# Kernel tuning notes

Hardware: AMD Instinct MI355X
Metric: run time of the kernel (lower is better)

## Reference

```python
"""Two layers of a hybrid causal decoder trunk.

Layer 0 (even): pre-RMSNorm -> ONE combined input projection whose columns are
partitioned between multi-head latent attention (MLA, low-rank compressed q and
kv, decoupled rotary key, QK-norm) and stick-breaking attention (no softmax, no
positions, strictly causal). Head outputs are concatenated -> ONE output
projection -> residual add. Then pre-RMSNorm -> SwiGLU FFN -> residual add.
Layer 1 (odd): pre-RMSNorm -> ONE combined projection for forgetting attention
(FoX: softmax attention with a cumulative log-forget-gate bias, QK-norm, no
rotary) -> output projection -> residual; pre-RMSNorm -> SwiGLU -> residual.

Inputs: x (BATCH, SEQ, D_MODEL) float32, positions (BATCH, SEQ) int32, weights.
Output: (BATCH, SEQ, D_MODEL).
"""
import jax, jax.numpy as jnp
from jax import lax
import numpy as np

D_MODEL = 1024
BATCH = 4
SEQ = 4096
DEPTH = 2

BLOCK_Q = 128
EPS = 1e-6
NEG_INF = -1e30
ROPE_THETA = 10000.0

MLA_HEADS = 8
MLA_Q_RANK = 256
MLA_KV_RANK = 128
MLA_NOPE = 64
MLA_ROPE = 32
MLA_QK = MLA_NOPE + MLA_ROPE
MLA_V = 64
SB_HEADS = 8
SB_DIM = 64
SB_WIDTH = SB_HEADS * SB_DIM
FOX_HEADS = 16
FOX_DIM = 64
FOX_WIDTH = FOX_HEADS * FOX_DIM
D_FF = ((8 * D_MODEL // 3 + 255) // 256) * 256

EVEN_IN = MLA_Q_RANK + MLA_KV_RANK + MLA_ROPE + 3 * SB_WIDTH
EVEN_OUT = MLA_HEADS * MLA_V + SB_WIDTH
ODD_IN = 3 * FOX_WIDTH + FOX_HEADS
ODD_OUT = FOX_WIDTH


def rms_norm(x, g):
    xf = x.astype(jnp.float32)
    y = xf * lax.rsqrt(jnp.mean(xf * xf, axis=-1, keepdims=True) + EPS)
    return (y * g.astype(jnp.float32)).astype(x.dtype)


def split_last(x, sizes):
    return jnp.split(x, [int(v) for v in np.cumsum(sizes)[:-1]], axis=-1)


def heads_first(x):
    return x.transpose(0, 2, 1, 3)


def merge_heads(x):
    b, h, s, d = x.shape
    return x.transpose(0, 2, 1, 3).reshape(b, s, h * d)


def rope_tail(x, positions):
    nope, r = x[..., :-MLA_ROPE], x[..., -MLA_ROPE:]
    half = MLA_ROPE // 2
    inv_freq = ROPE_THETA ** (-jnp.arange(half, dtype=jnp.float32) / half)
    ang = positions.astype(jnp.float32)[..., None] * inv_freq
    cos, sin = jnp.cos(ang)[:, :, None, :], jnp.sin(ang)[:, :, None, :]
    r1, r2 = r[..., :half].astype(jnp.float32), r[..., half:].astype(jnp.float32)
    rot = jnp.concatenate([r1 * cos - r2 * sin, r2 * cos + r1 * sin], axis=-1)
    return jnp.concatenate([nope, rot.astype(x.dtype)], axis=-1)


def sweep_query_blocks(block_fn, q):
    b, h, s, _ = q.shape
    out = lax.map(block_fn, jnp.arange(s // BLOCK_Q))
    nb, _, _, bq, dv = out.shape
    return out.transpose(1, 2, 0, 3, 4).reshape(b, h, nb * bq, dv)


def causal_softmax_attention(q, k, v, scale, decay=None):
    s = k.shape[2]
    k_idx = jnp.arange(s)

    def block(i):
        start = i * BLOCK_Q
        qb = lax.dynamic_slice_in_dim(q, start, BLOCK_Q, axis=2)
        logits = jnp.einsum('bhqd,bhkd->bhqk', qb, k).astype(jnp.float32) * scale
        if decay is not None:
            cq = lax.dynamic_slice_in_dim(decay, start, BLOCK_Q, axis=2)
            logits = logits + cq[..., :, None] - decay[..., None, :]
        q_idx = start + jnp.arange(BLOCK_Q)
        mask = k_idx[None, :] <= q_idx[:, None]
        p = jax.nn.softmax(jnp.where(mask, logits, NEG_INF), axis=-1)
        return jnp.einsum('bhqk,bhkd->bhqd', p.astype(v.dtype), v)

    return sweep_query_blocks(block, q)


def stick_breaking_attention(q, k, v):
    s = k.shape[2]
    scale = q.shape[-1] ** -0.5
    k_idx = jnp.arange(s)

    def block(i):
        start = i * BLOCK_Q
        qb = lax.dynamic_slice_in_dim(q, start, BLOCK_Q, axis=2)
        z = jnp.einsum('bhqd,bhkd->bhqk', qb, k).astype(jnp.float32) * scale
        q_idx = start + jnp.arange(BLOCK_Q)
        mask = k_idx[None, :] < q_idx[:, None]
        log_beta = jax.nn.log_sigmoid(z)
        log_1m_beta = jnp.where(mask, jax.nn.log_sigmoid(-z), 0.0)
        suffix = lax.cumsum(log_1m_beta, axis=3, reverse=True) - log_1m_beta
        a = jnp.where(mask, jnp.exp(log_beta + suffix), 0.0)
        return jnp.einsum('bhqk,bhkd->bhqd', a.astype(v.dtype), v)

    return sweep_query_blocks(block, q)


def even_mixer(h, positions, w_in, q_a_norm, w_q_up, kv_a_norm, w_kv_up, q_norm, k_norm, w_o):
    b, s, _ = h.shape
    proj = h @ w_in
    cq, ckv, k_rope, sb_qkv = split_last(proj, [MLA_Q_RANK, MLA_KV_RANK, MLA_ROPE, 3 * SB_WIDTH])
    q = (rms_norm(cq, q_a_norm) @ w_q_up).reshape(b, s, MLA_HEADS, MLA_QK)
    kv = (rms_norm(ckv, kv_a_norm) @ w_kv_up).reshape(b, s, MLA_HEADS, MLA_NOPE + MLA_V)
    k_nope, v = kv[..., :MLA_NOPE], kv[..., MLA_NOPE:]
    k_rope = jnp.broadcast_to(k_rope[:, :, None, :], (b, s, MLA_HEADS, MLA_ROPE))
    k = jnp.concatenate([k_nope, k_rope], axis=-1)
    q = rope_tail(rms_norm(q, q_norm), positions)
    k = rope_tail(rms_norm(k, k_norm), positions)
    mla = causal_softmax_attention(heads_first(q), heads_first(k), heads_first(v), MLA_QK ** -0.5)
    sq, sk, sv = [heads_first(t.reshape(b, s, SB_HEADS, SB_DIM)) for t in jnp.split(sb_qkv, 3, axis=-1)]
    sb = stick_breaking_attention(sq, sk, sv)
    o = jnp.concatenate([merge_heads(mla), merge_heads(sb)], axis=-1)
    return o @ w_o


def odd_mixer(h, w_in, f_bias, q_norm, k_norm, w_o):
    b, s, _ = h.shape
    proj = h @ w_in
    q, k, v, f_logit = split_last(proj, [FOX_WIDTH, FOX_WIDTH, FOX_WIDTH, FOX_HEADS])
    q = rms_norm(q.reshape(b, s, FOX_HEADS, FOX_DIM), q_norm)
    k = rms_norm(k.reshape(b, s, FOX_HEADS, FOX_DIM), k_norm)
    v = v.reshape(b, s, FOX_HEADS, FOX_DIM)
    log_f = jax.nn.log_sigmoid(f_logit.astype(jnp.float32) + f_bias.astype(jnp.float32))
    decay = lax.cumsum(log_f, axis=1).transpose(0, 2, 1)
    o = causal_softmax_attention(heads_first(q), heads_first(k), heads_first(v), FOX_DIM ** -0.5, decay)
    return merge_heads(o) @ w_o


def swiglu(h, w_gate, w_up, w_down):
    return (jax.nn.silu(h @ w_gate) * (h @ w_up)) @ w_down


def setup_inputs(seed: int = 0) -> dict:
    key = jax.random.key(seed)
    ks = iter(jax.random.split(key, 32))

    def dense(shape):
        return jax.random.normal(next(ks), shape, jnp.float32) * shape[0] ** -0.5

    def gain(n):
        return 1.0 + 0.1 * jax.random.normal(next(ks), (n,), jnp.float32)

    x = jax.random.normal(next(ks), (BATCH, SEQ, D_MODEL), jnp.float32)
    offsets = jax.random.randint(next(ks), (BATCH, 1), 0, SEQ, dtype=jnp.int32)
    positions = (offsets + jnp.arange(SEQ, dtype=jnp.int32)[None, :]).astype(jnp.int32)
    return {
        'x': x,
        'positions': positions,
        'l0_attn_norm': gain(D_MODEL),
        'l0_w_in': dense((D_MODEL, EVEN_IN)),
        'l0_mla_q_a_norm': gain(MLA_Q_RANK),
        'l0_mla_w_q_up': dense((MLA_Q_RANK, MLA_HEADS * MLA_QK)),
        'l0_mla_kv_a_norm': gain(MLA_KV_RANK),
        'l0_mla_w_kv_up': dense((MLA_KV_RANK, MLA_HEADS * (MLA_NOPE + MLA_V))),
        'l0_mla_q_norm': gain(MLA_QK),
        'l0_mla_k_norm': gain(MLA_QK),
        'l0_w_o': dense((EVEN_OUT, D_MODEL)),
        'l0_ffn_norm': gain(D_MODEL),
        'l0_w_gate': dense((D_MODEL, D_FF)),
        'l0_w_up': dense((D_MODEL, D_FF)),
        'l0_w_down': dense((D_FF, D_MODEL)),
        'l1_attn_norm': gain(D_MODEL),
        'l1_w_in': dense((D_MODEL, ODD_IN)),
        'l1_fox_f_bias': 3.0 + 0.5 * jax.random.normal(next(ks), (FOX_HEADS,), jnp.float32),
        'l1_fox_q_norm': gain(FOX_DIM),
        'l1_fox_k_norm': gain(FOX_DIM),
        'l1_w_o': dense((ODD_OUT, D_MODEL)),
        'l1_ffn_norm': gain(D_MODEL),
        'l1_w_gate': dense((D_MODEL, D_FF)),
        'l1_w_up': dense((D_MODEL, D_FF)),
        'l1_w_down': dense((D_FF, D_MODEL)),
    }


def reference(x, positions,
              l0_attn_norm, l0_w_in, l0_mla_q_a_norm, l0_mla_w_q_up, l0_mla_kv_a_norm,
              l0_mla_w_kv_up, l0_mla_q_norm, l0_mla_k_norm, l0_w_o,
              l0_ffn_norm, l0_w_gate, l0_w_up, l0_w_down,
              l1_attn_norm, l1_w_in, l1_fox_f_bias, l1_fox_q_norm, l1_fox_k_norm, l1_w_o,
              l1_ffn_norm, l1_w_gate, l1_w_up, l1_w_down):
    mixer_params = (
        (l0_attn_norm, l0_w_in, l0_mla_q_a_norm, l0_mla_w_q_up, l0_mla_kv_a_norm,
         l0_mla_w_kv_up, l0_mla_q_norm, l0_mla_k_norm, l0_w_o),
        (l1_attn_norm, l1_w_in, l1_fox_f_bias, l1_fox_q_norm, l1_fox_k_norm, l1_w_o),
    )
    ffn_params = (
        (l0_ffn_norm, l0_w_gate, l0_w_up, l0_w_down),
        (l1_ffn_norm, l1_w_gate, l1_w_up, l1_w_down),
    )
    for layer in range(DEPTH):
        norm_g, *mp = mixer_params[layer]
        h = rms_norm(x, norm_g)
        if layer % 2 == 0:
            x = x + even_mixer(h, positions, *mp)
        else:
            x = x + odd_mixer(h, *mp)
        f_norm, w_gate, w_up, w_down = ffn_params[layer]
        x = x + swiglu(rms_norm(x, f_norm), w_gate, w_up, w_down)
    return x
```

## Files before the change

kernel.hip:

```cpp
#include <hip/hip_runtime.h>
#include <cstdio>
#include <cstdint>
#include <cmath>

#ifndef MK_N_LAUNCHES
#define MK_N_LAUNCHES 1
#endif

namespace pg8 {
#define PG8_LAS __attribute__((address_space(3)))
typedef unsigned short bf16_t;
typedef short bf16x8 __attribute__((ext_vector_type(8)));
typedef float f32x4 __attribute__((ext_vector_type(4)));
typedef unsigned u32x4 __attribute__((ext_vector_type(4)));
typedef unsigned u32x2 __attribute__((ext_vector_type(2)));
constexpr int BM = 256, BK = 64, HALF = 128, HTB = HALF * BK * 2, STAGE_BYTES = 8 * HTB, NXCD = 8, WGM = 8;
#ifndef MK_WT
#define MK_WT 0
#endif
__device__ __forceinline__ void st16(void* p, u32x4 v) {
#if MK_WT
    asm volatile("global_store_dwordx4 %0, %1, off sc1\n\ts_nop 1" :: "v"(p), "v"(v) : "memory");
#else
    *(u32x4*)p = v;
#endif
}
__device__ __forceinline__ void st8(void* p, u32x2 v) {
#if MK_WT
    asm volatile("global_store_dwordx2 %0, %1, off sc1\n\ts_nop 1" :: "v"(p), "v"(v) : "memory");
#else
    *(u32x2*)p = v;
#endif
}

__host__ __device__ __forceinline__ int lds_byte(int r, int c) { const int st = (r >> 4) * 2 + (c >> 5), rr = r & 15, cc = c & 31, ob = rr * 64 + cc * 2; return st * 1024 + (ob ^ (((ob >> 9) & 1) << 5)); }
__host__ __device__ __forceinline__ void stage_rc(int b, int& R, int& C) { const int st = b / 1024, sb = b % 1024, swz = sb ^ (((sb >> 9) & 1) << 5); R = (st >> 1) * 16 + swz / 64; C = (st & 1) * 32 + (swz % 64) / 2; }
__host__ __device__ __forceinline__ int perm32(int rho) { const int n = rho >> 4, i = rho & 15; return 8 * (i >> 2) + 4 * n + (i & 3); }

struct Unit { int pm, pn, half; };
struct Gemm { const bf16_t* A; const bf16_t* Bt; int M, N, K, lda, split_pn, split_off; };

struct StaticOrder {
    int nM, nN, nwg, G, c;
    __host__ __device__ void init(int M, int N, int G_, int c_) { nM = M / BM; nN = N / BM; nwg = nM * nN; G = G_; c = c_; }
    __host__ __device__ bool next(int i, Unit& u) const {
        const long L = (long)i * G + c; if (L >= nwg) return false;
        int wgid = (int)L; { const int q = nwg / NXCD, r = nwg % NXCD, xcd = wgid % NXCD, off = wgid / NXCD; wgid = (xcd < r ? xcd * (q + 1) : r * (q + 1) + (xcd - r) * q) + off; }
        const int nig = WGM * nN, gid = wgid / nig, fm = gid * WGM, gsz = (nM - fm) < WGM ? (nM - fm) : WGM;
        u.pm = fm + ((wgid % nig) % gsz); u.pn = (wgid % nig) / gsz; u.half = 0; return true;
    }
};
struct HalfTailOrder : StaticOrder {
    __host__ __device__ bool next(int i, Unit& u) const {
        const int nfull = nwg / G;
        if (nwg - nfull * G != G / 2 || (G % 16) != 0) return StaticOrder::next(i, u);
        if (i < nfull) return StaticOrder::next(i, u);
        if (i > nfull) return false;
        const int k = c / NXCD, cc = (c % NXCD) + NXCD * (k >> 1);
        StaticOrder t = *this; t.c = cc; t.next(nfull, u); u.half = 1 + (k & 1); return true;
    }
};

__device__ __forceinline__ unsigned cvt_pk_bf16(float lo, float hi) { unsigned r; asm volatile("v_cvt_pk_bf16_f32 %0, %1, %2" : "=v"(r) : "v"(lo), "v"(hi)); return r; }
__device__ __forceinline__ float dot4(f32x4 v) { return (v[0] * v[0] + v[1] * v[1]) + (v[2] * v[2] + v[3] * v[3]); }
__device__ __forceinline__ float rs16(const float* ssq, int row, float invD) {
    const f32x4* p = (const f32x4*)(ssq + (size_t)row * 16); const f32x4 a = p[0], b = p[1], c = p[2], d = p[3];
    const float s = (((a[0] + a[1]) + (a[2] + a[3])) + ((b[0] + b[1]) + (b[2] + b[3]))) + (((c[0] + c[1]) + (c[2] + c[3])) + ((d[0] + d[1]) + (d[2] + d[3])));
    return __builtin_amdgcn_rsqf(s * invD + 1e-6f);
}
__device__ __forceinline__ float rs4(const float* ssq, int row, float invD) {
    const f32x4 a = *(const f32x4*)(ssq + (size_t)row * 4); return __builtin_amdgcn_rsqf(((a[0] + a[1]) + (a[2] + a[3])) * invD + 1e-6f);
}
__device__ __forceinline__ void rs8(const float* ssq, int row0, float invD, float (&rs)[8]) {
    f32x4 a[8];
#pragma unroll
    for (int i = 0; i < 8; ++i) a[i] = *(const f32x4*)(ssq + (size_t)(row0 + (i >> 2) * HALF + (i & 3) * 16) * 4);
#pragma unroll
    for (int i = 0; i < 8; ++i) rs[i] = __builtin_amdgcn_rsqf(((a[i][0] + a[i][1]) + (a[i][2] + a[i][3])) * invD + 1e-6f);
}
constexpr int SSQ_LDS_OFF = 131072 + 4096, SSQ_LDS_BYTES = 4096;
__device__ __forceinline__ void rs8_lds(const PG8_LAS unsigned char* ss, int rl0, float invD, float (&rs)[8]) {
    f32x4 a[8];
#pragma unroll
    for (int i = 0; i < 8; ++i) a[i] = *(const PG8_LAS f32x4*)(ss + (rl0 + (i >> 2) * HALF + (i & 3) * 16) * 16);
#pragma unroll
    for (int i = 0; i < 8; ++i) rs[i] = __builtin_amdgcn_rsqf(((a[i][0] + a[i][1]) + (a[i][2] + a[i][3])) * invD + 1e-6f);
}
__device__ __forceinline__ void rs4_lds(const PG8_LAS unsigned char* ss, int rl0, float invD, float (&rs)[4]) {
    f32x4 a[4];
#pragma unroll
    for (int i = 0; i < 4; ++i) a[i] = *(const PG8_LAS f32x4*)(ss + (rl0 + i * 16) * 16);
#pragma unroll
    for (int i = 0; i < 4; ++i) rs[i] = __builtin_amdgcn_rsqf(((a[i][0] + a[i][1]) + (a[i][2] + a[i][3])) * invD + 1e-6f);
}
template <int N> __device__ __forceinline__ void wait_v() { asm volatile("s_waitcnt vmcnt(%0)" :: "n"(N) : "memory"); }
constexpr int GAIN_LDS_OFF = SSQ_LDS_OFF + 2 * SSQ_LDS_BYTES;
__device__ __forceinline__ u32x4 pack8(f32x4 v0, f32x4 v1) { u32x4 w; w.x = cvt_pk_bf16(v0[0], v0[1]); w.y = cvt_pk_bf16(v0[2], v0[3]); w.z = cvt_pk_bf16(v1[0], v1[1]); w.w = cvt_pk_bf16(v1[2], v1[3]); return w; }
__device__ __forceinline__ size_t vimg_off(int bh, int s, int d) { return ((size_t)bh * 64 + (s >> 6)) * 4096 + (size_t)(((d >> 5) * 4 + ((s & 63) >> 4)) * 512 + (s & 15) * 32 + (d & 31)); }

struct EpiProj0 {
    static constexpr bool PERM = true, AFTER_DRAIN = false, SSQ_LDS = true, SPLIT = false;
    static constexpr int S0 = 0, S1 = 16;
    __device__ __forceinline__ const float* ssq_src(const Unit&) const { return ssqx; }
    bf16_t* O; bf16_t* SBK; bf16_t* SBV; const float* ssqx; float* ssq_cq; float* ssq_ckv; float* ssq_kr;
    __device__ __forceinline__ void init_lds(PG8_LAS unsigned char*, int) const {}
    __device__ __forceinline__ void wait_half0(const Unit& u, int wc) const { if (u.pn < 6) wait_v<6 + 8>(); else if (u.pn == 6 || wc != 0) wait_v<6 + 12>(); else wait_v<6 + 16>(); }
    template <int ai>
    __device__ __forceinline__ void half(const f32x4 (&acc)[2][2][4][2], const Unit& u, int wr, int wc, int fr_, int fq_, const PG8_LAS unsigned char* ss) const {
        int fr = fr_, fq = fq_; asm volatile("" : "+v"(fr), "+v"(fq));
        const int row0 = u.pm * BM + wr * 64 + fr, col0 = u.pn * BM + wc * 32 + 8 * fq;
        float rsv[4]; rs4_lds(ss, ai * HALF + wr * 64 + fr, 1.0f / 1024.0f, rsv);
#pragma unroll
            for (int m = 0; m < 4; ++m) {
                const int row = row0 + ai * HALF + m * 16; const float rs = rsv[m];
                float part[2];
#pragma unroll
                for (int bj = 0; bj < 2; ++bj) { const f32x4 v0 = acc[ai][bj][m][0] * rs, v1 = acc[ai][bj][m][1] * rs; part[bj] = dot4(v0) + dot4(v1);
                    if (u.pn == 2 || u.pn == 3) { const int cc = (u.pn - 2) * 256 + bj * HALF + wc * 32 + 8 * fq, hd = cc >> 6, ch = (cc & 63) >> 3;
                        st16(SBK + ((size_t)((row >> 12) * 8 + hd) * 64 + ((row & 4095) >> 6)) * 4096 + (size_t)ch * 512 + (size_t)(row & 63) * 8, pack8(v0, v1)); }
                    else if (u.pn == 4 || u.pn == 5) { const int cc = (u.pn - 4) * 256 + bj * HALF + wc * 32 + 8 * fq;
                        st16(SBV + vimg_off((row >> 12) * 8 + (cc >> 6), row & 4095, cc & 63), pack8(v0, v1)); }
                    else st16(O + (size_t)row * 2048 + col0 + bj * HALF, pack8(v0, v1)); }
                if (u.pn == 6 || u.pn == 7) { float p = (u.pn == 6) ? part[0] + part[1] : part[0]; p += __shfl_xor(p, 16); p += __shfl_xor(p, 32);
                    if (fq == 0) ((u.pn == 6) ? ssq_cq : ssq_ckv)[(size_t)row * 4 + wc] = p;
                    if (u.pn == 7 && wc == 0) { float p1 = part[1]; p1 += __shfl_xor(p1, 16); p1 += __shfl_xor(p1, 32); if (fq == 0) ssq_kr[row] = p1; } }
            }
    }
};
struct EpiUp {
    static constexpr bool PERM = true, AFTER_DRAIN = false, SSQ_LDS = true, SPLIT = false;
    static constexpr int S0 = 0, S1 = 16;
    __device__ __forceinline__ const float* ssq_src(const Unit& u) const { return u.pn < 3 ? ssq_cq : ssq_ckv; }
    bf16_t* Q; bf16_t* KM; bf16_t* V; const float* ssq_cq; const float* ssq_ckv; const float* ssq_kr; const bf16_t* PROJ0; const float* RT; const float* kn;
    __device__ __forceinline__ void init_lds(PG8_LAS unsigned char*, int) const {}
    __device__ __forceinline__ void wait_half0(const Unit& u, int) const { if (u.pn == 3 || u.pn == 4) wait_v<6>(); else wait_v<6 + 8>(); }
    template <int AI>
    __device__ __forceinline__ void half(const f32x4 (&acc)[2][2][4][2], const Unit& u, int wr, int wc, int fr_, int fq_, const PG8_LAS unsigned char* ss) const {
        int fr = fr_, fq = fq_; asm volatile("" : "+v"(fr), "+v"(fq));
        const int row0 = u.pm * BM + wr * 64 + fr;
        if (u.pn == 3 || u.pn == 4) {
          if constexpr (AI == 1) {
            const int head = 4 * (u.pn - 3) + wc;
            float rsv[8]; rs8_lds(ss, wr * 64 + fr, 1.0f / 128.0f, rsv);
            f32x4 gk[2][2];
#pragma unroll
            for (int bj = 0; bj < 2; ++bj) { gk[bj][0] = *(const f32x4*)(kn + 32 * bj + 8 * fq); gk[bj][1] = *(const f32x4*)(kn + 32 * bj + 8 * fq + 4); }
            const f32x4 gr1 = *(const f32x4*)(kn + 64 + 4 * fq), gr2 = *(const f32x4*)(kn + 80 + 4 * fq);
#pragma unroll
            for (int aim = 0; aim < 4; ++aim) { const int ai = aim >> 1;
                float kr[4]; u32x2 k1[4], k2[4]; f32x4 cs[4], sn[4];
#pragma unroll
                for (int m = (aim & 1) * 2; m < (aim & 1) * 2 + 2; ++m) { const int row = row0 + ai * HALF + m * 16;
                    kr[m] = ssq_kr[row];
                    k1[m] = *(const u32x2*)(PROJ0 + (size_t)row * 2048 + 1920 + 4 * fq); k2[m] = *(const u32x2*)(PROJ0 + (size_t)row * 2048 + 1936 + 4 * fq);
                    cs[m] = *(const f32x4*)(RT + (size_t)row * 32 + 4 * fq); sn[m] = *(const f32x4*)(RT + (size_t)row * 32 + 16 + 4 * fq); }
#pragma unroll
                for (int m = (aim & 1) * 2; m < (aim & 1) * 2 + 2; ++m) {
                    const int row = row0 + ai * HALF + m * 16; const float rs = rsv[ai * 4 + m];
                    float ss = (dot4(acc[ai][0][m][0]) + dot4(acc[ai][0][m][1])) + (dot4(acc[ai][1][m][0]) + dot4(acc[ai][1][m][1]));
                    ss += __shfl_xor(ss, 16); ss += __shfl_xor(ss, 32);
                    const float hr = __builtin_amdgcn_rsqf((ss * rs * rs + kr[m]) * (1.0f / 96.0f) + 1e-6f), f = hr * rs;
                    bf16_t* kd = KM + ((size_t)((row >> 12) * 8 + head) * 64 + ((row & 4095) >> 6)) * 6144 + (size_t)(row & 63) * 8;
#pragma unroll
                    for (int bj = 0; bj < 2; ++bj) st16(kd + (size_t)(4 * bj + fq) * 512, pack8(acc[ai][bj][m][0] * (gk[bj][0] * f), acc[ai][bj][m][1] * (gk[bj][1] * f)));
                    const f32x4 g1 = gr1 * hr, g2 = gr2 * hr; const u32x2 a1 = k1[m], a2 = k2[m];
                    const f32x4 r1 = (f32x4){__builtin_bit_cast(float, a1.x << 16), __builtin_bit_cast(float, a1.x & 0xffff0000u), __builtin_bit_cast(float, a1.y << 16), __builtin_bit_cast(float, a1.y & 0xffff0000u)} * g1;
                    const f32x4 r2 = (f32x4){__builtin_bit_cast(float, a2.x << 16), __builtin_bit_cast(float, a2.x & 0xffff0000u), __builtin_bit_cast(float, a2.y << 16), __builtin_bit_cast(float, a2.y & 0xffff0000u)} * g2;
                    const f32x4 o1 = r1 * cs[m] - r2 * sn[m], o2 = r2 * cs[m] + r1 * sn[m];
                    u32x2 w1, w2; w1.x = cvt_pk_bf16(o1[0], o1[1]); w1.y = cvt_pk_bf16(o1[2], o1[3]); w2.x = cvt_pk_bf16(o2[0], o2[1]); w2.y = cvt_pk_bf16(o2[2], o2[3]);
                    st8(kd + (size_t)(8 + (fq >> 1)) * 512 + (fq & 1) * 4, w1); st8(kd + (size_t)(10 + (fq >> 1)) * 512 + (fq & 1) * 4, w2);
                }
            }
          }
        } else {
            constexpr int ai = AI;
            const bool isq = u.pn < 3; const int colt = isq ? u.pn * 256 : (u.pn - 5) * 256;
            const int col0 = colt + wc * 32 + 8 * fq;
            float rsv[4]; rs4_lds(ss, ai * HALF + wr * 64 + fr, isq ? 1.0f / 256.0f : 1.0f / 128.0f, rsv);
#pragma unroll
                for (int m = 0; m < 4; ++m) {
                    const int row = row0 + ai * HALF + m * 16; const float rs = rsv[m];
#pragma unroll
                    for (int bj = 0; bj < 2; ++bj) { const int c = col0 + bj * HALF;
                        st16(isq ? Q + (size_t)row * 768 + c : V + vimg_off((row >> 12) * 8 + (c >> 6), row & 4095, c & 63), pack8(acc[ai][bj][m][0] * rs, acc[ai][bj][m][1] * rs)); }
                }
        }
    }
};
template <bool BASE_BF16, bool FINAL>
struct EpiRes {
    static constexpr bool PERM = false, AFTER_DRAIN = true, SSQ_LDS = false, SPLIT = false;
    static constexpr int S0 = 0, S1 = 0;
    const void* base; float* out; bf16_t* XB; float* ssq;
    __device__ __forceinline__ void fused(const f32x4 (&acc)[2][2][4][2], const Unit& u, int wr, int wc, int fr_, int fq_, PG8_LAS unsigned char* lds, int tid) const {
        int fr = fr_, fq = fq_; asm volatile("" : "+v"(fr), "+v"(fq));
        const int row0 = u.pm * BM + wr * 64 + fr, col0 = u.pn * BM + wc * 32 + 4 * fq;
        PG8_LAS float* P = (PG8_LAS float*)lds;
#pragma unroll
        for (int ai = 0; ai < 2; ++ai) {
            f32x4 b[4][2][2];
#pragma unroll
            for (int m = 0; m < 4; ++m) { const size_t off = (size_t)(row0 + ai * HALF + m * 16) * 1024 + col0;
#pragma unroll
                for (int bj = 0; bj < 2; ++bj)
#pragma unroll
                    for (int n = 0; n < 2; ++n) {
                        if (BASE_BF16) { const u32x2 w = *(const u32x2*)((const bf16_t*)base + off + bj * HALF + n * 16);
                            b[m][bj][n] = (f32x4){__builtin_bit_cast(float, w.x << 16), __builtin_bit_cast(float, w.x & 0xffff0000u), __builtin_bit_cast(float, w.y << 16), __builtin_bit_cast(float, w.y & 0xffff0000u)}; }
                        else b[m][bj][n] = __builtin_nontemporal_load((const f32x4*)((const float*)base + off + bj * HALF + n * 16)); } }
#pragma unroll
            for (int m = 0; m < 4; ++m) { const size_t off = (size_t)(row0 + ai * HALF + m * 16) * 1024 + col0; float p = 0.f;
#pragma unroll
                for (int bj = 0; bj < 2; ++bj)
#pragma unroll
                    for (int n = 0; n < 2; ++n) { const f32x4 x = b[m][bj][n] + acc[ai][bj][m][n];
                        if (FINAL) __builtin_nontemporal_store(x, (f32x4*)(out + off + bj * HALF + n * 16));
                        else { p += dot4(x); u32x2 w; w.x = cvt_pk_bf16(x[0], x[1]); w.y = cvt_pk_bf16(x[2], x[3]); st8(XB + off + bj * HALF + n * 16, w); } }
                if (!FINAL) { p += __shfl_xor(p, 16); p += __shfl_xor(p, 32); if (fq == 0) P[(ai * HALF + wr * 64 + m * 16 + fr) * 4 + wc] = p; } }
        }
        if (!FINAL) {
            asm volatile("s_waitcnt lgkmcnt(0)" ::: "memory"); __builtin_amdgcn_s_barrier(); asm volatile("" ::: "memory");
            if (tid < 256) { const f32x4 q = *(const PG8_LAS f32x4*)(P + tid * 4); ssq[(size_t)(u.pm * BM + tid) * 4 + u.pn] = (q[0] + q[1]) + (q[2] + q[3]); }
        }
    }
};
struct EpiGU {
    static constexpr bool PERM = true, AFTER_DRAIN = false, SSQ_LDS = true, SPLIT = false;
    static constexpr int S0 = SPLIT ? 4 : 0, S1 = SPLIT ? 4 : 8;
    __device__ __forceinline__ const float* ssq_src(const Unit&) const { return ssqx; }
    bf16_t* H; const float* ssqx;
    __device__ __forceinline__ void init_lds(PG8_LAS unsigned char*, int) const {}
    __device__ __forceinline__ void wait_half0(const Unit&, int) const { wait_v<6 + 4>(); }
    template <int ai>
    __device__ __forceinline__ void half(const f32x4 (&acc)[2][2][4][2], const Unit& u, int wr, int wc, int fr_, int fq_, const PG8_LAS unsigned char* ss) const {
        if (ai == 1 && u.half != 0) return;
        int fr = fr_, fq = fq_; asm volatile("" : "+v"(fr), "+v"(fq));
        const int row0 = u.pm * BM + (u.half == 2 ? HALF : 0) + wr * 64 + fr, col0 = u.pn * 128 + wc * 32 + 8 * fq;
        float msv[4];
#pragma unroll
        for (int i = 0; i < 4; ++i) { const f32x4 a = *(const PG8_LAS f32x4*)(ss + (ai * HALF + wr * 64 + fr + i * 16) * 16); msv[i] = ((a[0] + a[1]) + (a[2] + a[3])) * (1.0f / 1024.0f) + 1e-6f; }
#pragma unroll
            for (int m = 0; m < 4; ++m) {
                const int row = row0 + ai * HALF + m * 16; const float ms = msv[m], cneg = -1.4426950408889634f * __builtin_amdgcn_rsqf(ms);
                f32x4 h[2];
#pragma unroll
                for (int n = 0; n < 2; ++n) { const f32x4 g = acc[ai][0][m][n], up = acc[ai][1][m][n]; const f32x4 a = g * cneg;
                    f32x4 t; t[0] = __builtin_amdgcn_exp2f(a[0]); t[1] = __builtin_amdgcn_exp2f(a[1]); t[2] = __builtin_amdgcn_exp2f(a[2]); t[3] = __builtin_amdgcn_exp2f(a[3]);
                    const f32x4 d = t * ms + ms;
                    f32x4 r; r[0] = __builtin_amdgcn_rcpf(d[0]); r[1] = __builtin_amdgcn_rcpf(d[1]); r[2] = __builtin_amdgcn_rcpf(d[2]); r[3] = __builtin_amdgcn_rcpf(d[3]);
                    h[n] = (g * up) * r; }
                __builtin_nontemporal_store(pack8(h[0], h[1]), (u32x4*)(H + (size_t)row * 2816 + col0));
            }
    }
};
struct EpiProj1 {
    static constexpr bool PERM = true, AFTER_DRAIN = false, SSQ_LDS = true, SPLIT = false;
    static constexpr int S0 = 0, S1 = 16;
    __device__ __forceinline__ const float* ssq_src(const Unit&) const { return ssqx; }
    bf16_t* Q; bf16_t* K; bf16_t* V; const float* ssqx; const float* qg; const float* kg; float qscale; const PG8_LAS unsigned char* gl;
    __device__ __forceinline__ void init_lds(PG8_LAS unsigned char* lds, int tid) const { if (tid < 128) ((PG8_LAS float*)(lds + GAIN_LDS_OFF))[tid] = tid < 64 ? qg[tid] * qscale : kg[tid - 64]; }
    __device__ __forceinline__ void wait_half0(const Unit&, int) const { wait_v<6 + 8>(); }
    template <int ai>
    __device__ __forceinline__ void half(const f32x4 (&acc)[2][2][4][2], const Unit& u, int wr, int wc, int fr_, int fq_, const PG8_LAS unsigned char* ss) const {
        int fr = fr_, fq = fq_; asm volatile("" : "+v"(fr), "+v"(fq));
        const int row0 = u.pm * BM + wr * 64 + fr;
        float rsv[4]; rs4_lds(ss, ai * HALF + wr * 64 + fr, 1.0f / 1024.0f, rsv);
        if (u.pn < 8) {
            const bool isq = u.pn < 4; bf16_t* dst = isq ? Q : K;
            const int head = 4 * (u.pn & 3) + wc, colh = head * 64 + 8 * fq;
            f32x4 gv[2][2];
#pragma unroll
            for (int bj = 0; bj < 2; ++bj)
#pragma unroll
                for (int n = 0; n < 2; ++n) gv[bj][n] = *(const PG8_LAS f32x4*)(gl + (isq ? 0 : 256) + (32 * bj + 8 * fq + 4 * n) * 4);
#pragma unroll
                for (int m = 0; m < 4; ++m) {
                    const int row = row0 + ai * HALF + m * 16; const float rs = rsv[m];
                    float ss2 = (dot4(acc[ai][0][m][0]) + dot4(acc[ai][0][m][1])) + (dot4(acc[ai][1][m][0]) + dot4(acc[ai][1][m][1]));
                    ss2 += __shfl_xor(ss2, 16); ss2 += __shfl_xor(ss2, 32);
                    const float f = rs * __builtin_amdgcn_rsqf(ss2 * (rs * rs) * (1.0f / 64.0f) + 1e-6f);
                    const size_t kimg = ((size_t)((row >> 12) * 16 + head) * 64 + ((row & 4095) >> 6)) * 4096 + (size_t)(row & 63) * 8;
#pragma unroll
                    for (int bj = 0; bj < 2; ++bj) st16(isq ? dst + (size_t)row * 1024 + colh + 32 * bj : dst + kimg + (size_t)(4 * bj + fq) * 512, pack8(acc[ai][bj][m][0] * (gv[bj][0] * f), acc[ai][bj][m][1] * (gv[bj][1] * f)));
                }
        } else {
            const int col0 = (u.pn - 8) * 256 + wc * 32 + 8 * fq;
#pragma unroll
                for (int m = 0; m < 4; ++m) {
                    const int row = row0 + ai * HALF + m * 16; const float rs = rsv[m];
#pragma unroll
                    for (int bj = 0; bj < 2; ++bj) { const int c = col0 + bj * HALF, hd = c >> 6, d = c & 63;
                        st16(V + vimg_off((row >> 12) * 16 + hd, row & 4095, d), pack8(acc[ai][bj][m][0] * rs, acc[ai][bj][m][1] * rs)); }
                }
        }
    }
};

__device__ __forceinline__ void stage4(const void* b0, const void* b0q, const void* b1, const void* b1q, unsigned v0, unsigned d0, unsigned d1) {
    asm volatile(""
                 "s_mov_b32 m0, %5\n\ts_nop 0\n\tglobal_load_lds_dwordx4 %0, %1\n\t"
                 "s_mov_b32 m0, %6\n\ts_nop 0\n\tglobal_load_lds_dwordx4 %0, %2\n\t"
                 "s_mov_b32 m0, %7\n\ts_nop 0\n\tglobal_load_lds_dwordx4 %0, %3\n\t"
                 "s_mov_b32 m0, %8\n\ts_nop 0\n\tglobal_load_lds_dwordx4 %0, %4"
                 :: "v"(v0), "s"(b0), "s"(b0q), "s"(b1), "s"(b1q), "s"(d0), "s"(d0 + 8192u), "s"(d1), "s"(d1 + 8192u) : "memory");
}
__device__ __forceinline__ void stage1(const void* b0, unsigned v0, unsigned d0) {
    asm volatile("s_nop 4\n\ts_mov_b32 m0, %2\n\ts_nop 0\n\tglobal_load_lds_dwordx4 %0, %1" :: "v"(v0), "s"(b0), "s"(d0) : "memory");
}
template <class Epi, class Sched, bool ALIGN_EPI>
__device__ __forceinline__ void gemm_phase(PG8_LAS unsigned char* lds, const Gemm g, const Sched& S, const Epi& E) {
    const int tid = threadIdx.x, wid = __builtin_amdgcn_readfirstlane(tid >> 6), lane = tid & 63, wr = wid >> 2, wc = wid & 3, fr = lane & 15, fq = lane >> 4;
    const int K = g.K, nt = K / BK, lda = g.lda;
    unsigned voffA, voffB;
    { int R, C; stage_rc(tid * 16, R, C); const int Rb = Epi::PERM ? ((R & ~31) + perm32(R & 31)) : R;
        voffA = (unsigned)(R * lda + C) * 2u; voffB = (unsigned)(Rb * K + C) * 2u; }
    const size_t qvoffA = (size_t)64 * lda * 2, qvoffB = (size_t)64 * K * 2;
    const size_t kstep = (size_t)(BK * 2);
    const size_t hstepA = (size_t)HALF * lda * 2, hstepB = (size_t)HALF * K * 2;
    const size_t tstepA = 2 * hstepA, tstepB = 2 * hstepB;
    const unsigned ldsw = (unsigned)wid * 1024u, ldsu = (unsigned)(size_t)lds;
    const int aoff = lds_byte(wr * 64 + fr, fq * 8), boff = lds_byte(wc * 32 + fr, fq * 8);
#define PG8_ABASE(u) ((const char*)g.A + ((u).pn >= g.split_pn ? (size_t)g.split_off * 2 : (size_t)0) + (size_t)(u).pm * tstepA + ((u).half == 2 ? hstepA : (size_t)0))
#define PG8_BBASE(u) ((const char*)g.Bt + (size_t)(u).pn * tstepB)
#define PG8_SA(b, h) (((b) * 2 + (h)) * HTB)
#define PG8_SB(b, h) ((4 + (b) * 2 + (h)) * HTB)
#define PG8_STAGE(bufoff, gbase, voff) do { _Pragma("unroll") for (int _i = 0; _i < 2; ++_i) \
        __builtin_amdgcn_global_load_lds((const unsigned*)((const char*)(gbase) + (voff)[_i]), (PG8_LAS unsigned*)(lds + (bufoff) + ldsw + _i * 8192), 16, 0, 0); } while (0)
#define PG8_STAGE2(buf0, base0, buf1, base1, voff) stage4((base0), (base0) + q##voff, (base1), (base1) + q##voff, (voff), ldsu + (buf0) + ldsw, ldsu + (buf1) + ldsw)
#define PG8_LDA(dst, b, h) do { _Pragma("unroll") for (int m = 0; m < 4; ++m) _Pragma("unroll") for (int k = 0; k < 2; ++k) dst[m][k] = *(const PG8_LAS bf16x8*)(lds + PG8_SA(b, h) + aoff + m * 2048 + k * 1024); } while (0)
#define PG8_LDB(dst, b, h) do { _Pragma("unroll") for (int n = 0; n < 2; ++n) _Pragma("unroll") for (int k = 0; k < 2; ++k) dst[n][k] = *(const PG8_LAS bf16x8*)(lds + PG8_SB(b, h) + boff + n * 2048 + k * 1024); } while (0)
#define PG8_MMA(ai, bj, At, Bt, Z) do { __builtin_amdgcn_s_setprio(1); _Pragma("unroll") for (int m = 0; m < 4; ++m) _Pragma("unroll") for (int n = 0; n < 2; ++n) { \
        f32x4 c_; if constexpr (Z) c_ = (f32x4){0.f, 0.f, 0.f, 0.f}; else c_ = acc[ai][bj][m][n];     \
        c_ = __builtin_amdgcn_mfma_f32_16x16x32_bf16(Bt[n][0], At[m][0], c_, 0, 0, 0); acc[ai][bj][m][n] = __builtin_amdgcn_mfma_f32_16x16x32_bf16(Bt[n][1], At[m][1], c_, 0, 0, 0); } \
        __builtin_amdgcn_s_setprio(0); } while (0)
#define PG8_WAIT_V(n) asm volatile("s_waitcnt vmcnt(" #n ")" ::: "memory")
#define PG8_WAIT_L(n) asm volatile("s_waitcnt lgkmcnt(" #n ")" ::: "memory")
#define PG8_BAR __builtin_amdgcn_s_barrier()
#define PG8_SCHED __builtin_amdgcn_sched_barrier(0)
    Unit cur, nxt; int ui = 0;
    if (!S.next(0, cur)) return;
    if constexpr (!Epi::AFTER_DRAIN) E.init_lds(lds, tid);
    f32x4 acc[2][2][4][2];
    bf16x8 At[4][2], B0[2][2], B1[2][2];
    const char* cA = PG8_ABASE(cur); const char* cB = PG8_BBASE(cur);
    PG8_STAGE2(PG8_SB(0, 0), cB, PG8_SB(0, 1), cB + hstepB, voffB); PG8_STAGE2(PG8_SA(0, 0), cA, PG8_SA(0, 1), cA + hstepA, voffA);
    if (wr == 1) PG8_BAR;
    PG8_WAIT_V(2); PG8_BAR;
    PG8_STAGE2(PG8_SB(1, 0), cB + kstep, PG8_SB(1, 1), cB + hstepB + kstep, voffB);
    PG8_WAIT_V(4); PG8_BAR;
#define PG8_ITER(FA, ZF, t) do { \
            const bool last = ((t) == nt - 2); \
            const char* a1 = cA + (size_t)((t) + 1) * kstep; \
            const char* a2 = last ? nA : cA + (size_t)((t) + 2) * kstep; const char* b2 = last ? nB : cB + (size_t)((t) + 2) * kstep; \
            const char* b3 = b2 + kstep; \
            PG8_LDB(B0, 0, 0); PG8_LDB(B1, 0, 1); PG8_SCHED; PG8_LDA(At, 0, 0); \
            if constexpr (FA) { wait_v<8 + 1 + Epi::S0 + Epi::S1>(); } else { PG8_STAGE2(PG8_SA(1, 0), a1, PG8_SA(1, 1), a1 + hstepA, voffA); PG8_WAIT_V(8); } \
            PG8_WAIT_L(0); PG8_BAR; PG8_MMA(0, 0, At, B0, ZF); PG8_MMA(0, 1, At, B1, ZF); PG8_BAR; PG8_SCHED; \
            PG8_LDA(At, 0, 1); PG8_STAGE2(PG8_SB(0, 0), b2, PG8_SB(0, 1), b2 + hstepB, voffB); \
            if constexpr (FA) { wait_v<6 + 1 + Epi::S1>(); } else PG8_WAIT_V(6); \
            PG8_WAIT_L(0); PG8_BAR; if (cur.half == 0) { PG8_MMA(1, 0, At, B0, ZF); PG8_MMA(1, 1, At, B1, ZF); } PG8_BAR; PG8_SCHED; \
            PG8_LDB(B0, 1, 0); PG8_LDB(B1, 1, 1); PG8_SCHED; PG8_LDA(At, 1, 0); PG8_STAGE2(PG8_SA(0, 0), a2, PG8_SA(0, 1), a2 + hstepA, voffA); \
            if constexpr (FA) { wait_v<8 + 1 + Epi::S1>(); } else PG8_WAIT_V(8); \
            PG8_WAIT_L(0); PG8_BAR; PG8_MMA(0, 0, At, B0, false); PG8_MMA(0, 1, At, B1, false); PG8_BAR; PG8_SCHED; \
            PG8_LDA(At, 1, 1); PG8_STAGE2(PG8_SB(1, 0), b3, PG8_SB(1, 1), b3 + hstepB, voffB); \
            if constexpr (Epi::SPLIT) { \
                  \
                if (last) { E.template half<0>(acc, cur, wr, wc, fr, fq, lds + SSQ_LDS_OFF + (ui & 1) * SSQ_LDS_BYTES); E.wait_half0(cur, wc); } else PG8_WAIT_V(6); \
            } else PG8_WAIT_V(6); \
            PG8_WAIT_L(0); PG8_BAR; if (cur.half == 0) { PG8_MMA(1, 0, At, B0, false); PG8_MMA(1, 1, At, B1, false); } PG8_BAR; PG8_SCHED; \
        } while (0)
#define PG8_SSQ_DMA() do { if constexpr (Epi::SSQ_LDS) {     \
            const char* sb = (const char*)(E.ssq_src(cur) + (size_t)(cur.pm * BM + (cur.half == 2 ? HALF : 0) + wc * 64) * 4); \
            unsigned l16 = threadIdx.x; asm volatile("" : "+v"(l16)); l16 = (l16 & 63u) * 16u;     \
            stage1(sb, l16, ldsu + SSQ_LDS_OFF + (ui & 1) * SSQ_LDS_BYTES + wc * 1024); } } while (0)
    constexpr bool PRE = !Epi::AFTER_DRAIN;
    bool has_next = Epi::AFTER_DRAIN ? false : S.next(1, nxt);
    const char* nA = has_next ? PG8_ABASE(nxt) : cA; const char* nB = has_next ? PG8_BBASE(nxt) : cB;
    PG8_SSQ_DMA();
    PG8_ITER(false, true, 0);
    for (;;) {
        for (int t = 2; t < nt; t += 2) PG8_ITER(false, false, t);
        if constexpr (PRE) { if (has_next) { PG8_STAGE2(PG8_SA(1, 0), nA + kstep, PG8_SA(1, 1), nA + kstep + hstepA, voffA); } }
        if constexpr (ALIGN_EPI) { if (wr == 0) PG8_BAR; }
        if constexpr (!Epi::AFTER_DRAIN) { if constexpr (!Epi::SPLIT) E.template half<0>(acc, cur, wr, wc, fr, fq, lds + SSQ_LDS_OFF + (ui & 1) * SSQ_LDS_BYTES);
                                           E.template half<1>(acc, cur, wr, wc, fr, fq, lds + SSQ_LDS_OFF + (ui & 1) * SSQ_LDS_BYTES); }
        if (!has_next) break;
        cur = nxt; cA = nA; cB = nB; ++ui;
        if constexpr (ALIGN_EPI) { if (wr == 1) PG8_BAR; }
        has_next = Epi::AFTER_DRAIN ? false : S.next(ui + 1, nxt);
        nA = has_next ? PG8_ABASE(nxt) : cA; nB = has_next ? PG8_BBASE(nxt) : cB;
        PG8_SSQ_DMA();
        if constexpr (PRE) PG8_ITER(true, true, 0); else PG8_ITER(false, true, 0);
    }
#undef PG8_ITER
#undef PG8_SSQ_DMA
    PG8_WAIT_V(0);
    if constexpr (!ALIGN_EPI) { if (wr == 0) PG8_BAR; }
    PG8_BAR;
    if constexpr (Epi::AFTER_DRAIN) E.fused(acc, cur, wr, wc, fr, fq, lds, tid);
#undef PG8_ABASE
#undef PG8_BBASE
#undef PG8_SA
#undef PG8_SB
#undef PG8_STAGE
#undef PG8_STAGE2
#undef PG8_LDA
#undef PG8_LDB
#undef PG8_MMA
#undef PG8_WAIT_V
#undef PG8_WAIT_L
#undef PG8_BAR
#undef PG8_SCHED
}
}

constexpr int NWAVES = 8;
constexpr int NB = 4, SEQ = 4096, T = NB * SEQ, D = 1024, FF = 2816;
constexpr float LOG2E = 1.4426950408889634f;
constexpr float C2_MLA = 0.10206207261596575f * LOG2E;
constexpr float C2_64 = 0.125f * LOG2E;
constexpr int NPHASE = 14;
constexpr int N_LAUNCHES = MK_N_LAUNCHES;

constexpr size_t MiB = 1u << 20;
#if defined(PROBE_PHASE)
constexpr size_t WS_CTL = 0, CTL_ZERO_BYTES = 1 * MiB;
#else
constexpr size_t WS_CTL = 0, CTL_ZERO_BYTES = 64 * 1024;
#endif
constexpr size_t WS_W0IN = 1 * MiB, WS_UP0 = 5 * MiB, WS_WO0 = 6 * MiB, WS_GU0 = 8 * MiB, WS_WD0 = 19 * MiB;
constexpr size_t WS_W1IN = 25 * MiB, WS_WO1 = 31 * MiB, WS_GU1 = 33 * MiB, WS_WD1 = 44 * MiB, WS_WF = 50 * MiB;
constexpr size_t WS_SSQX = 51 * MiB, WS_SSQC = 52 * MiB, WS_SSQKV = 52 * MiB + 512 * 1024, WS_LOGF = 53 * MiB, WS_DEC = 54 * MiB;
constexpr size_t WS_XB = 56 * MiB, WS_O = 88 * MiB, WS_R = 120 * MiB, WS_ROPE = 216 * MiB, WS_QAUG = 218 * MiB, WS_KAUG = 226 * MiB, WS_SBK = WS_R + 64 * MiB, WS_SBV = WS_R + 80 * MiB, WS_END = 234 * MiB;
constexpr size_t R_PROJ0 = WS_R, R_KNOPE = WS_R + 64 * MiB, R_H = WS_R, R_Q1 = WS_R, R_K1 = WS_R + 32 * MiB, R_V1 = WS_R + 64 * MiB;
constexpr size_t DO_QM = 0, DO_KM = 24 * MiB, DO_VM = 48 * MiB;
#if defined(PROBE_PHASE)
constexpr int CW_BAR = 4096, CW_Q10 = 32768;
#else
constexpr int CW_BAR = 4096, CW_Q10 = 12288;
#endif
constexpr int CW_LOGF = CW_Q10 + 64;

constexpr int RING_OFF = 0, RING_BYTES = 131072;
constexpr int LDSCTL_OFF = RING_BYTES, MISC_OFF = LDSCTL_OFF + 320;
constexpr int LDS_BYTES = 147456;

#define GAS __attribute__((address_space(1)))
#define LAS __attribute__((address_space(3)))
typedef unsigned short bf16;
typedef unsigned v4u __attribute__((ext_vector_type(4)));
typedef float f32x4 __attribute__((ext_vector_type(4)));
typedef GAS unsigned gu32;
#define RLX_AGENT __ATOMIC_RELAXED, __HIP_MEMORY_SCOPE_AGENT
#define LDS_WAIT() asm volatile("s_waitcnt lgkmcnt(0)" ::: "memory")
__device__ __forceinline__ unsigned f2bf(float f) { unsigned u = __builtin_bit_cast(unsigned, f); return (u + 0x7fffu + ((u >> 16) & 1u)) >> 16; }
__device__ __forceinline__ unsigned pk2(float lo, float hi) { return f2bf(lo) | (f2bf(hi) << 16); }
__device__ __forceinline__ float bflo(unsigned w) { return __builtin_bit_cast(float, w << 16); }
__device__ __forceinline__ float bfhi(unsigned w) { return __builtin_bit_cast(float, w & 0xffff0000u); }


namespace att {
using bf16x8 = __attribute__((ext_vector_type(8))) short;
using s16x4 = __attribute__((ext_vector_type(4))) short;
using f32x16 = __attribute__((ext_vector_type(16))) float;
using u32x4 = __attribute__((ext_vector_type(4))) unsigned;
typedef unsigned short bf16;
constexpr int NW = 8, QBLK = 32, QB = 256, KVBLK = 64, NSLOT = 3, VSLOTB = 8192;
#define SBAR() __builtin_amdgcn_sched_barrier(0)
__device__ __forceinline__ int crow(int r, int hi) { return (r & 3) + 8 * (r >> 2) + 4 * hi; }
template <bool STRICT> __device__ __forceinline__ void cmask(f32x16& p0, f32x16& p1, int jb, int qrel, int hi) {
    const float NEG = -INFINITY; const int kb = 64 * jb + 4 * hi + (STRICT ? 1 : 0);
#pragma unroll
    for (int r = 0; r < 16; ++r) { const int kv = kb + (r & 3) + 8 * (r >> 2); if (kv > qrel) p0[r] = NEG; if (kv + 32 > qrel) p1[r] = NEG; }
}
__device__ __forceinline__ void glds16(const void* sbase, unsigned voff, unsigned lds_dst) { unsigned keep;
    asm volatile("s_nop 4\n\ts_mov_b32 %0, m0\n\ts_mov_b32 m0, %3\n\ts_nop 0\n\tglobal_load_lds_dwordx4 %1, %2\n\ts_mov_b32 m0, %0" : "=&s"(keep) : "v"(voff), "s"(sbase), "s"(lds_dst) : "memory"); }
__device__ __forceinline__ const char* uni_ptr(const void* p) { const unsigned long long v = (unsigned long long)p; const unsigned lo = __builtin_amdgcn_readfirstlane((unsigned)v), hi = __builtin_amdgcn_readfirstlane((unsigned)(v >> 32));
    return (const char*)(((unsigned long long)hi << 32) | lo); }
typedef float f32x2_t __attribute__((ext_vector_type(2))); typedef __bf16 bf16x2_t __attribute__((ext_vector_type(2)));
__device__ __forceinline__ unsigned cvtpk_s(float lo, float hi) { f32x2_t v = {lo, hi}; bf16x2_t b = __builtin_convertvector(v, bf16x2_t); return __builtin_bit_cast(unsigned, b); }
#define WAIT_BAR(N) asm volatile("s_waitcnt vmcnt(" #N ") lgkmcnt(0)\n\ts_barrier" ::: "memory")
typedef __attribute__((address_space(3))) const char* lds_cptr;
typedef short v4i16_t __attribute__((ext_vector_type(4)));
__device__ __forceinline__ void kload2(bf16x8* kf, lds_cptr kp, int j) { kf[2 * j] = *(const __attribute__((address_space(3))) bf16x8*)(kp + j * 2048); kf[2 * j + 1] = *(const __attribute__((address_space(3))) bf16x8*)(kp + j * 2048 + 512); }
__device__ __forceinline__ s16x4 vtr(lds_cptr p) { return __builtin_bit_cast(s16x4, __builtin_amdgcn_ds_read_tr16_b64_v4i16((__attribute__((address_space(3))) v4i16_t*)p)); }
#define MF32(a, b, c) __builtin_amdgcn_mfma_f32_32x32x16_bf16(a, b, c, 0, 0, 0)
__device__ __forceinline__ void pv(f32x16* o, int vb, bf16x8 pa0, bf16x8 pa1, bf16x8 pa2, bf16x8 pa3) {
#pragma unroll
    for (int d0 = 0; d0 < 2; ++d0) { s16x4 lo[4], hi[4];
#pragma unroll
        for (int ks = 0; ks < 4; ++ks) {
            asm volatile("ds_read_b64_tr_b16 %0,%1 offset:%c2" : "=&v"(lo[ks]) : "v"(vb), "i"(d0 * 4096 + ks * 1024) : "memory");
            asm volatile("ds_read_b64_tr_b16 %0,%1 offset:%c2" : "=&v"(hi[ks]) : "v"(vb), "i"(d0 * 4096 + ks * 1024 + 512) : "memory"); }
        asm volatile("s_waitcnt lgkmcnt(0)" ::: "memory"); SBAR();
#define PK(k) (bf16x8){lo[k][0], lo[k][1], lo[k][2], lo[k][3], hi[k][0], hi[k][1], hi[k][2], hi[k][3]}
        o[d0] = MF32(pa0, PK(0), o[d0]); o[d0] = MF32(pa1, PK(1), o[d0]); o[d0] = MF32(pa2, PK(2), o[d0]); o[d0] = MF32(pa3, PK(3), o[d0]);
#undef PK
    }
}

__device__ __forceinline__ void sb_task(const bf16* Qp, const bf16* Kp, const bf16* Vp, bf16* Op, int qs, char* wlds) {
    int tid = threadIdx.x; asm volatile("" : "+v"(tid));
    const int lane = tid & 63, r32 = lane & 31, hi = lane >> 5;
    bf16x8 qr[4];
#pragma unroll
    for (int j = 0; j < 4; ++j) qr[j] = *reinterpret_cast<const bf16x8*>(Qp + (size_t)(qs + r32) * 2048 + 16 * j + 8 * hi);
    f32x16 o[2]; o[0] = f32x16{}; o[1] = f32x16{};
    float Pc = 1.0f;
    const unsigned ldsb = (unsigned)__builtin_amdgcn_readfirstlane((unsigned)(uintptr_t)wlds);
    const int vb = (int)ldsb + ((lane >> 4) & 1) * 32 + (lane & 3) * 8 + (4 * hi + ((lane & 15) >> 2)) * 64;
    const char* vbase = uni_ptr(Vp);
    for (int k0 = qs; k0 >= 0; k0 -= 32) {
        const int tk = k0 >> 6, half = (k0 >> 5) & 1;
        if (k0 == qs || half == 1) {
#pragma unroll
            for (int w = 0; w < 8; ++w) glds16(vbase + (size_t)tk * 8192 + w * 1024, (unsigned)lane * 16u, ldsb + w * 1024);
        }
        bf16x8 kf[4];
#pragma unroll
        for (int j = 0; j < 4; ++j) kf[j] = *reinterpret_cast<const bf16x8*>(Kp + (size_t)tk * 4096 + (size_t)(2 * j + hi) * 512 + (half * 32 + r32) * 8);
        f32x16 C = f32x16{};
#pragma unroll
        for (int j = 0; j < 4; ++j) C = MF32(kf[j], qr[j], C);
        if (k0 == qs) {
#pragma unroll
            for (int r = 0; r < 16; ++r) if (crow(r, hi) >= r32) C[r] = -INFINITY;
        }
        float gp[4];
#pragma unroll
        for (int g = 0; g < 4; ++g) {
            float rr[4], bb[4];
#pragma unroll
            for (int i = 0; i < 4; ++i) { const float e = __builtin_amdgcn_exp2f(fminf(C[4 * g + i], 115.0f)); rr[i] = __builtin_amdgcn_rcpf(1.0f + e); bb[i] = e * rr[i]; }
            const float s2 = rr[3], s1 = rr[3] * rr[2], s0 = s1 * rr[1]; gp[g] = s0 * rr[0];
            C[4 * g + 3] = bb[3]; C[4 * g + 2] = bb[2] * s2; C[4 * g + 1] = bb[1] * s1; C[4 * g] = bb[0] * s0;
        }
        float GP[8];
#pragma unroll
        for (int g = 0; g < 4; ++g) { auto sw = __builtin_amdgcn_permlane32_swap(__float_as_uint(gp[g]), __float_as_uint(gp[g]), false, false); GP[2 * g] = __uint_as_float(sw[0]); GP[2 * g + 1] = __uint_as_float(sw[1]); }
        float GS[8]; float gs = Pc;
#pragma unroll
        for (int G = 7; G >= 0; --G) { GS[G] = gs; gs *= GP[G]; }
        Pc = gs;
        { const unsigned sel = 0u - (unsigned)hi;
#pragma unroll
          for (int g = 0; g < 4; ++g) { const float m0 = __uint_as_float((__float_as_uint(GS[2 * g]) & ~sel) | (__float_as_uint(GS[2 * g + 1]) & sel));
#pragma unroll
              for (int i = 0; i < 4; ++i) C[4 * g + i] *= m0; } }
        const u32x4 pw0 = (u32x4){cvtpk_s(C[0], C[1]), cvtpk_s(C[2], C[3]), cvtpk_s(C[4], C[5]), cvtpk_s(C[6], C[7])};
        const u32x4 pw1 = (u32x4){cvtpk_s(C[8], C[9]), cvtpk_s(C[10], C[11]), cvtpk_s(C[12], C[13]), cvtpk_s(C[14], C[15])};
        asm volatile("s_waitcnt vmcnt(0)" ::: "memory"); SBAR();
        { const int vbh = vb + half * 2048;
#pragma unroll
          for (int d0 = 0; d0 < 2; ++d0) { s16x4 lo[2], hh[2];
#pragma unroll
              for (int ks = 0; ks < 2; ++ks) {
                  asm volatile("ds_read_b64_tr_b16 %0,%1 offset:%c2" : "=&v"(lo[ks]) : "v"(vbh), "i"(d0 * 4096 + ks * 1024) : "memory");
                  asm volatile("ds_read_b64_tr_b16 %0,%1 offset:%c2" : "=&v"(hh[ks]) : "v"(vbh), "i"(d0 * 4096 + ks * 1024 + 512) : "memory"); }
              asm volatile("s_waitcnt lgkmcnt(0)" ::: "memory"); SBAR();
              o[d0] = MF32(__builtin_bit_cast(bf16x8, pw0), ((bf16x8){lo[0][0], lo[0][1], lo[0][2], lo[0][3], hh[0][0], hh[0][1], hh[0][2], hh[0][3]}), o[d0]);
              o[d0] = MF32(__builtin_bit_cast(bf16x8, pw1), ((bf16x8){lo[1][0], lo[1][1], lo[1][2], lo[1][3], hh[1][0], hh[1][1], hh[1][2], hh[1][3]}), o[d0]); } }
        if (__all(Pc < 0x1p-134f)) break;
    }
    asm volatile("s_waitcnt vmcnt(0)" ::: "memory");
#pragma unroll
    for (int r = 0; r < 16; ++r)
#pragma unroll
        for (int d0 = 0; d0 < 2; ++d0) Op[(size_t)(qs + crow(r, hi)) * 1024 + 32 * d0 + r32] = (bf16)f2bf(o[d0][r]);
}
struct AttnArgs { const bf16* Q; const bf16* K; const bf16* V; bf16* O; const bf16* QA; const bf16* KA; int ldq, ldk, ldv, ldo, lda; float mref; const float* RT; const float* qn; };
template <int KS, bool FOX = false> struct Lay { static constexpr int KSLOTB = FOX ? (2 * KS - 1) * 1024 : KS * 2048, LDS_K = 0, LDS_V = NSLOT * KSLOTB, LDS_WS = LDS_V + NSLOT * VSLOTB, LDS_OST = LDS_WS + NW * 256, LDS_BYTES = LDS_OST + NW * 4096; };

template <int KS, bool FOX, bool NOSUB = false>
__device__ __forceinline__ void attn_unit(const AttnArgs& A, int qb, int tbeg, char* shm) {
    typedef Lay<KS, FOX> L;
    constexpr int KSLOTB = L::KSLOTB, LDS_K = L::LDS_K, LDS_V = L::LDS_V, LDS_WS = L::LDS_WS, LDS_OST = L::LDS_OST, NX = FOX ? 1 : 2 * KS - 8;
    int tid = threadIdx.x; asm volatile("" : "+v"(tid));
    const int lane = tid & 63, r32 = lane & 31, hi = lane >> 5; const int wid = __builtin_amdgcn_readfirstlane(tid >> 6);
    const int q0 = qb * QB;
    const unsigned lds0 = (unsigned)(uintptr_t)shm;
    float* wsf = (float*)(shm + LDS_WS) + wid * 64;
    const bool xk = (NX > 0) && (wid < NX);
    constexpr long KTILEB = (FOX ? 8 : 2 * KS) * 1024;
    const char* kbase = uni_ptr(A.K) + (long)tbeg * KTILEB + wid * 1024; const char* kbase2 = FOX ? uni_ptr(A.KA) + (long)tbeg * KVBLK * A.lda * 2 : kbase + 8 * 1024;
    const char* vbase = uni_ptr(A.V) + (long)tbeg * 8192 + wid * 1024;
    const unsigned koff = (unsigned)lane * 16u;
    const unsigned koff2 = FOX ? (unsigned)(lane * A.lda + wid * 8) * 2u : koff;
    const unsigned voff = (unsigned)lane * 16u;
    const long kst = KTILEB, kst2 = FOX ? (long)KVBLK * A.lda * 2 : kst, vst = 8192;
    const unsigned kdst = lds0 + LDS_K + wid * 1024, kdst2 = lds0 + LDS_K + (8 + wid) * 1024, vdst = lds0 + LDS_V + wid * 1024;
#define DMA_K(t, s) do { glds16(kbase + (long)(t) * kst, koff, (unsigned)__builtin_amdgcn_readfirstlane(kdst + (s) * KSLOTB)); \
        if (xk) glds16(kbase2 + (long)(t) * kst2, koff2, (unsigned)__builtin_amdgcn_readfirstlane(kdst2 + (s) * KSLOTB)); } while (0)
#define DMA_V(t, s) glds16(vbase + (long)(t) * vst, voff, (unsigned)__builtin_amdgcn_readfirstlane(vdst + (s) * VSLOTB))
#define WAITB(Na, Nb) do { if (xk) { WAIT_BAR(Nb); } else { WAIT_BAR(Na); } } while (0)
    const int vb0 = (int)(lds0 + LDS_V) + ((lane >> 4) & 1) * 32 + (lane & 3) * 8 + (4 * hi + ((lane & 15) >> 2)) * 64;
    const lds_cptr shm3 = (lds_cptr)shm; const lds_cptr kp0 = shm3 + LDS_K + hi * 1024 + r32 * 16;
    const lds_cptr kpa = shm3 + LDS_K + 8192 + r32 * 16 - (KS - 1) * 2048;
    const lds_cptr vp0 = shm3 + LDS_V + ((lane >> 4) & 1) * 32 + (lane & 3) * 8 + (4 * hi + ((lane & 15) >> 2)) * 64;
    bf16x8 kf[2 * KS];
    const int NT = (q0 + QB) / KVBLK - tbeg;
    DMA_K(0, 0); DMA_V(0, 0); DMA_K(1, 1);
    bf16x8 qr[KS];
    { const bf16* Qw = A.Q + (long)(q0 + wid * QBLK + r32) * A.ldq;
#pragma unroll
      for (int d0 = 0; d0 < (FOX ? KS - 1 : KS); ++d0) qr[d0] = *reinterpret_cast<const bf16x8*>(Qw + d0 * 16 + hi * 8);
      if (FOX) { qr[KS - 1] = *reinterpret_cast<const bf16x8*>(A.QA + (long)(q0 + wid * QBLK + r32) * A.lda); if (hi) qr[KS - 1] = bf16x8{0, 0, 0, 0, 0, 0, 0, 0}; } }
    if constexpr (!FOX && KS == 6) {
        float qf[6][8]; float ss = 0.f;
#pragma unroll
        for (int j = 0; j < 6; ++j) { const u32x4 w = __builtin_bit_cast(u32x4, qr[j]);
            qf[j][0] = __builtin_bit_cast(float, w.x << 16); qf[j][1] = __builtin_bit_cast(float, w.x & 0xffff0000u); qf[j][2] = __builtin_bit_cast(float, w.y << 16); qf[j][3] = __builtin_bit_cast(float, w.y & 0xffff0000u);
            qf[j][4] = __builtin_bit_cast(float, w.z << 16); qf[j][5] = __builtin_bit_cast(float, w.z & 0xffff0000u); qf[j][6] = __builtin_bit_cast(float, w.w << 16); qf[j][7] = __builtin_bit_cast(float, w.w & 0xffff0000u);
#pragma unroll
            for (int e = 0; e < 8; ++e) ss += qf[j][e] * qf[j][e]; }
        { auto rr = __builtin_amdgcn_permlane32_swap(__float_as_uint(ss), __float_as_uint(ss), false, false); ss = __uint_as_float(rr[0]) + __uint_as_float(rr[1]); }
        const float rn = 0.14724445f * __builtin_amdgcn_rsqf(ss * (1.0f / 96.0f) + 1e-6f);
        const float* rt = A.RT + (size_t)(q0 + wid * QBLK + r32) * 32 + 8 * hi;
#pragma unroll
        for (int j = 0; j < 4; ++j)
#pragma unroll
            for (int e = 0; e < 8; ++e) qf[j][e] *= rn * A.qn[16 * j + 8 * hi + e];
#pragma unroll
        for (int e = 0; e < 8; ++e) { const float r1 = qf[4][e] * rn * A.qn[64 + 8 * hi + e], r2 = qf[5][e] * rn * A.qn[80 + 8 * hi + e], c = rt[e], sn = rt[16 + e];
            qf[4][e] = r1 * c - r2 * sn; qf[5][e] = r2 * c + r1 * sn; }
#pragma unroll
        for (int j = 0; j < 6; ++j) { const u32x4 w = (u32x4){cvtpk_s(qf[j][0], qf[j][1]), cvtpk_s(qf[j][2], qf[j][3]), cvtpk_s(qf[j][4], qf[j][5]), cvtpk_s(qf[j][6], qf[j][7])}; qr[j] = __builtin_bit_cast(bf16x8, w); }
    }
    const float mref = (FOX || NOSUB) ? 0.f : A.mref;
    float l_reg = 0.f; f32x16 o[2]; o[0] = f32x16{}; o[1] = f32x16{};
    const f32x16 zz = f32x16{};
    const int qrel = wid * QBLK + r32;
#define CMASK(P0, P1, t) do { int jb_ = (t) - (NT - 4); if (jb_ >= 0) cmask<false>(P0, P1, jb_, qrel, hi); } while (0)
#define EX(v) __builtin_amdgcn_exp2f((v) - mref)
    f32x16 pA0, pA1, pB0, pB1;
    int s_prev = 0, s_cur = 0, s_next = 1;
#define ROT() do { s_prev = s_cur; s_cur = s_next; s_next = (s_next == NSLOT - 1) ? 0 : s_next + 1; } while (0)
    DMA_K(2, 2);
    WAITB(3, 5);
    { const lds_cptr kb = kp0;
#pragma unroll
      for (int d0 = 0; d0 < KS; ++d0) {
          const lds_cptr kq = (FOX && d0 == KS - 1) ? kpa : kb;
          const bf16x8 b0 = *(const __attribute__((address_space(3))) bf16x8*)(kq + d0 * 2048), b1 = *(const __attribute__((address_space(3))) bf16x8*)(kq + d0 * 2048 + 512);
          if (d0 == 0) { pA0 = MF32(b0, qr[0], zz); pA1 = MF32(b1, qr[0], zz); } else { pA0 = MF32(b0, qr[d0], pA0); pA1 = MF32(b1, qr[d0], pA1); } } }
    CMASK(pA0, pA1, 0);
#pragma unroll
    for (int r = 0; r < 16; ++r) { pA0[r] = EX(pA0[r]); pA1[r] = EX(pA1[r]); }
    WAITB(0, 0);
    DMA_K(3, 0); DMA_V(1, 1);
    ROT();
#pragma unroll
    for (int j = 0; j < KS; ++j) kload2(kf, ((FOX && j == KS - 1) ? kpa : kp0) + s_cur * KSLOTB, j);
    WAITB(2, 3);
    s16x4 vlo[8], vhi[8]; u32x4 pw0, pw1, pw2, pw3;
#define PKW(P, B) cvtpk_s(P[B], P[B + 1])
#define PAF(k) __builtin_bit_cast(bf16x8, pw##k)
#define VFR(i) (bf16x8){vlo[i][0], vlo[i][1], vlo[i][2], vlo[i][3], vhi[i][0], vhi[i][1], vhi[i][2], vhi[i][3]}
#define PIN(x) asm volatile("" : "+v"(x))
#define GAPA(MF, A0, A1, A2, A3, W0, W1, PW) do { MF; sacc += A0; sacc += A1; sacc += A2; sacc += A3; PIN(sacc); W0; W1; PIN(PW); SBAR(); } while (0)
#define GAPB(MF, X, B) do { MF; X[B] = EX(X[B]); X[B + 1] = EX(X[B + 1]); X[B + 2] = EX(X[B + 2]); X[B + 3] = EX(X[B + 3]); PIN(X); SBAR(); } while (0)
#define VRD(i) do { vlo[i] = vtr(vp_ + (((i) >> 2) * 4096 + ((i) & 3) * 1024)); vhi[i] = vtr(vp_ + (((i) >> 2) * 4096 + ((i) & 3) * 1024 + 512)); } while (0)
#define KRD(G, j) do { if constexpr (KS > (j)) { if (G) { kload2(kf, ((FOX && (j) == KS - 1) ? kpa : kp0) + s_next * KSLOTB, j); SBAR(); } } } while (0)
#define XQK(C0, C1, j) do { if constexpr (KS > (j)) { C0 = MF32(kf[2 * (j)], qr[j], C0); C1 = MF32(kf[2 * (j) + 1], qr[j], C1); SBAR(); } } while (0)
#define STEP(C0, C1, P0, P1, t, GK, GV, GL) do { SBAR(); \
    const lds_cptr vp_ = vp0 + s_prev * VSLOTB; \
    VRD(0); SBAR(); float sacc = (P0[0] + P0[1]); \
    GAPA(C0 = MF32(kf[0], qr[0], zz), P0[2], P0[3], P0[4], P0[5],     pw0[0] = PKW(P0, 0), pw0[1] = PKW(P0, 2), pw0); \
    VRD(4); SBAR(); GAPA(C1 = MF32(kf[1], qr[0], zz), P0[6], P0[7], P0[8], P0[9],     pw0[2] = PKW(P0, 4), pw0[3] = PKW(P0, 6), pw0); \
    VRD(1); SBAR(); GAPA(C0 = MF32(kf[2], qr[1], C0),   P0[10], P0[11], P0[12], P0[13], pw1[0] = PKW(P0, 8), pw1[1] = PKW(P0, 10), pw1); \
    VRD(5); SBAR(); GAPA(C1 = MF32(kf[3], qr[1], C1),   P0[14], P0[15], P1[0], P1[1],   pw1[2] = PKW(P0, 12), pw1[3] = PKW(P0, 14), pw1); \
    VRD(2); SBAR(); GAPA(C0 = MF32(kf[4], qr[2], C0),   P1[2], P1[3], P1[4], P1[5],     pw2[0] = PKW(P1, 0), pw2[1] = PKW(P1, 2), pw2); \
    VRD(6); SBAR(); GAPA(C1 = MF32(kf[5], qr[2], C1),   P1[6], P1[7], P1[8], P1[9],     pw2[2] = PKW(P1, 4), pw2[3] = PKW(P1, 6), pw2); \
    VRD(3); SBAR(); GAPA(C0 = MF32(kf[6], qr[3], C0),   P1[10], P1[11], P1[12], P1[13], pw3[0] = PKW(P1, 8), pw3[1] = PKW(P1, 10), pw3); \
    VRD(7); SBAR(); GAPA(C1 = MF32(kf[7], qr[3], C1),   P1[14], P1[15], 0.f, 0.f,       pw3[2] = PKW(P1, 12), pw3[3] = PKW(P1, 14), pw3); \
    XQK(C0, C1, 4); XQK(C0, C1, 5); \
    l_reg += sacc; \
    if (GK) { DMA_K((t) + 3, s_cur); } if (GV) { DMA_V((t) + 1, s_next); } \
    CMASK(C0, C1, t); \
    SBAR(); \
    GAPB(o[0] = MF32(PAF(0), VFR(0), o[0]), C0, 0); \
    GAPB(o[1] = MF32(PAF(0), VFR(4), o[1]), C0, 4); \
    KRD(GL, 0); GAPB(o[0] = MF32(PAF(1), VFR(1), o[0]), C0, 8); \
    KRD(GL, 1); GAPB(o[1] = MF32(PAF(1), VFR(5), o[1]), C0, 12); \
    KRD(GL, 2); GAPB(o[0] = MF32(PAF(2), VFR(2), o[0]), C1, 0); \
    KRD(GL, 3); GAPB(o[1] = MF32(PAF(2), VFR(6), o[1]), C1, 4); \
    KRD(GL, 4); GAPB(o[0] = MF32(PAF(3), VFR(3), o[0]), C1, 8); \
    KRD(GL, 5); GAPB(o[1] = MF32(PAF(3), VFR(7), o[1]), C1, 12); \
    } while (0)
    int t = 1;
#undef CMASK
#define CMASK(P0, P1, t) do {} while (0)
    for (; t + 5 < NT; t += 2) {
        STEP(pB0, pB1, pA0, pA1, t, true, true, true);     WAITB(2, 3); ROT();
        STEP(pA0, pA1, pB0, pB1, t + 1, true, true, true); WAITB(2, 3); ROT();
    }
#undef CMASK
#define CMASK(P0, P1, t) do { int jb_ = (t) - (NT - 4); if (jb_ >= 0) cmask<false>(P0, P1, jb_, qrel, hi); } while (0)
#define ENDW(tt) do { if ((tt) + 3 < NT) { WAITB(2, 3); } else if ((tt) + 2 < NT) { WAITB(1, 1); } else { WAITB(0, 0); } } while (0)
    for (; t + 1 < NT; t += 2) {
        STEP(pB0, pB1, pA0, pA1, t, (t + 3 < NT), (t + 1 < NT), (t + 1 < NT));     ENDW(t);     ROT();
        STEP(pA0, pA1, pB0, pB1, t + 1, (t + 4 < NT), (t + 2 < NT), (t + 2 < NT)); ENDW(t + 1); ROT();
    }
    STEP(pB0, pB1, pA0, pA1, NT - 1, false, false, false);
    { float sacc = pB0[0] + pB0[1];
#pragma unroll
      for (int r = 2; r < 16; ++r) sacc += pB0[r];
#pragma unroll
      for (int r = 0; r < 16; ++r) sacc += pB1[r];
      l_reg += sacc;
      pw0 = (u32x4){PKW(pB0, 0), PKW(pB0, 2), PKW(pB0, 4), PKW(pB0, 6)}; pw1 = (u32x4){PKW(pB0, 8), PKW(pB0, 10), PKW(pB0, 12), PKW(pB0, 14)};
      pw2 = (u32x4){PKW(pB1, 0), PKW(pB1, 2), PKW(pB1, 4), PKW(pB1, 6)}; pw3 = (u32x4){PKW(pB1, 8), PKW(pB1, 10), PKW(pB1, 12), PKW(pB1, 14)};
      SBAR(); pv(o, vb0 + s_cur * VSLOTB, PAF(0), PAF(1), PAF(2), PAF(3)); }
#undef PKW
#undef PAF
#undef VFR
#undef PIN
#undef GAPA
#undef GAPB
#undef VRD
#undef KRD
#undef XQK
#undef STEP
#undef ENDW
    { auto rr = __builtin_amdgcn_permlane32_swap(__float_as_uint(l_reg), __float_as_uint(l_reg), false, false); l_reg = __uint_as_float(rr[0]) + __uint_as_float(rr[1]); }
    if (hi == 0) wsf[32 + r32] = l_reg; asm volatile("s_waitcnt lgkmcnt(0)" ::: "memory");
    float rli[16];
#pragma unroll
    for (int r = 0; r < 16; ++r) rli[r] = __builtin_amdgcn_rcpf(wsf[32 + crow(r, hi)]);
    bf16* Ow = A.O + (long)(q0 + wid * QBLK) * A.ldo;
    { bf16* stg = (bf16*)(shm + LDS_OST) + wid * 2048;
#pragma unroll
      for (int r = 0; r < 16; ++r) { const int orow = crow(r, hi);
#pragma unroll
          for (int d0 = 0; d0 < 2; ++d0) stg[orow * 64 + d0 * 32 + r32] = (bf16)f2bf(o[d0][r] * rli[r]); }
      asm volatile("s_waitcnt lgkmcnt(0)" ::: "memory");
#pragma unroll
      for (int i = 0; i < 4; ++i) { const int row = i * 8 + (lane >> 3), ch = lane & 7; const u32x4 v = *(const u32x4*)(stg + row * 64 + ch * 8); pg8::st16(Ow + (long)row * A.ldo + ch * 8, v); } }
    asm volatile("s_waitcnt lgkmcnt(0)\n\ts_barrier" ::: "memory");
#undef DMA_K
#undef DMA_V
#undef WAITB
#undef CMASK
#undef EX
#undef ROT
}
#undef SBAR
#undef WAIT_BAR
}

#define XB_TMO      128
#define XB_XCNT(j)  (256  + 64 * (j))
#define XB_XSUB(j)  (1280 + 64 * (j))
#define XB_XGEN(j)  (2304 + 64 * (j))
#define XB_TOP      3328
#define XB_TOPGEN   3392
#define XCD_BAR_WORDS 3456
#define XB_SPIN_CAP (1u << 18)
__device__ __forceinline__ unsigned xb_ld(unsigned* p)              { return __hip_atomic_load(p, __ATOMIC_RELAXED, __HIP_MEMORY_SCOPE_AGENT); }
__device__ __forceinline__ unsigned xb_add(unsigned* p, unsigned v) { return __hip_atomic_fetch_add(p, v, __ATOMIC_RELAXED, __HIP_MEMORY_SCOPE_AGENT); }
__device__ __forceinline__ unsigned xb_xcc_id() { return (unsigned)__builtin_amdgcn_s_getreg((3 << 11) | 20) & 0xFu; }
#define XB_SPIN(cond, bar) do { unsigned _sp = 0; while (cond) { __builtin_amdgcn_s_sleep(1); \
    if ((++_sp & 255u) == 0u) { if (xb_ld(&(bar)[XB_TMO])) break; if (_sp > XB_SPIN_CAP) { atomicAdd(&(bar)[XB_TMO], 1u); break; } } } } while (0)
struct XcdBarrier { unsigned* bar; unsigned x; volatile LAS unsigned* st; };
__device__ __forceinline__ XcdBarrier xcd_barrier_post(unsigned* bar, volatile LAS unsigned* st) {
    XcdBarrier b; b.bar = bar; b.x = xb_xcc_id(); b.st = st;
    if (threadIdx.x == 0) (void)xb_add(&bar[XB_XCNT(b.x)], 1u);
    return b;
}
__device__ __forceinline__ void xcd_barrier_complete(unsigned* bar, unsigned x, unsigned& nloc, unsigned& nx) {
    const unsigned G = gridDim.x * gridDim.y * gridDim.z;
    unsigned sum, cnt, mine, sp = 0u;
    for (;;) {
        sum = 0u; cnt = 0u; mine = 0u;
#pragma unroll
        for (unsigned j = 0; j < 16; ++j) { const unsigned c = xb_ld(&bar[XB_XCNT(j)]); sum += c; cnt += (c > 0u) ? 1u : 0u; mine = (j == x) ? c : mine; }
        if (sum == G) break;
        __builtin_amdgcn_s_sleep(1);
        if ((++sp & 255u) == 0u) { if (xb_ld(&bar[XB_TMO])) break; if (sp > XB_SPIN_CAP) { atomicAdd(&bar[XB_TMO], 1u); break; } }
    }
    nloc = mine > 0u ? mine : 1u; nx = cnt > 0u ? cnt : 1u;
}
__device__ __forceinline__ void xcd_barrier(const XcdBarrier& b) {
    asm volatile("s_waitcnt vmcnt(0)" ::: "memory");
    __syncthreads();
    if (threadIdx.x == 64) { __builtin_amdgcn_fence(__ATOMIC_ACQUIRE, "agent"); asm volatile("s_waitcnt vmcnt(0)" ::: "memory"); }
    if (threadIdx.x == 0) {
        unsigned* bar = b.bar;
        __builtin_amdgcn_s_waitcnt(0);
        unsigned nloc = b.st[0], nx = b.st[1];
        if (nloc == 0u) { xcd_barrier_complete(bar, b.x, nloc, nx); b.st[0] = nloc; b.st[1] = nx; }
        const unsigned k = b.st[3] + 1u; b.st[3] = k;
        const unsigned old = xb_add(&bar[XB_XSUB(b.x)], 1u);
        if (old + 1u == k * nloc) {
            __builtin_amdgcn_fence(__ATOMIC_RELEASE, "agent");
            asm volatile("s_waitcnt vmcnt(0)" ::: "memory");
            (void)xb_add(&bar[XB_TOP], 1u);
        }
        XB_SPIN(xb_ld(&bar[XB_TOP]) < k * nx, bar);
    }
    __syncthreads();
}

struct Args { const void* in[25]; float* out; unsigned char* ws; int ph_lo, ph_hi, li, pad; };
struct Frame {
    LAS unsigned char* lds; volatile LAS unsigned* MISC; gu32* ctl;
    int tid, lane, wave, vcu, G;
};
__device__ __forceinline__ float wave_sum(float v) {
#pragma unroll
    for (int o = 1; o < 64; o <<= 1) v += __shfl_xor(v, o);
    return v;
}

enum { MAT_W0IN = 0, MAT_UP0, MAT_WO0, MAT_GU0, MAT_WD0, MAT_W1IN, MAT_WO1, MAT_GU1, MAT_WD1, NMAT };
template <bool RSC>
__device__ __forceinline__ void conv_body(const float* src, int ldw, const float* rs8, float csc, bf16* dst, int Kd, int nsub) {
#pragma unroll
    for (int j = 0; j < 4; ++j) {
        if (j < nsub) {
            f32x4 v[8]; f32x4 r0 = {1.f, 1.f, 1.f, 1.f}, r1 = {1.f, 1.f, 1.f, 1.f};
#pragma unroll
            for (int i = 0; i < 8; ++i) v[i] = __builtin_nontemporal_load((const GAS f32x4*)(src + (size_t)(64 * j + i) * ldw));
            if (RSC) { r0 = *(const GAS f32x4*)(rs8 + 64 * j); r1 = *(const GAS f32x4*)(rs8 + 64 * j + 4); }
            const float sc[8] = {r0[0] * csc, r0[1] * csc, r0[2] * csc, r0[3] * csc, r1[0] * csc, r1[1] * csc, r1[2] * csc, r1[3] * csc};
#pragma unroll
            for (int r = 0; r < 4; ++r) { v4u o; o.x = pk2(v[0][r] * sc[0], v[1][r] * sc[1]); o.y = pk2(v[2][r] * sc[2], v[3][r] * sc[3]); o.z = pk2(v[4][r] * sc[4], v[5][r] * sc[5]); o.w = pk2(v[6][r] * sc[6], v[7][r] * sc[7]);
                pg8::st16(dst + (size_t)r * Kd + 64 * j, o); }
        } else {
#pragma unroll
            for (int r = 0; r < 4; ++r) *(GAS v4u*)(dst + (size_t)r * Kd + 64 * j) = (v4u){0u, 0u, 0u, 0u};
        }
    }
}
__device__ __forceinline__ void conv_task(const Args& a, int mat, int it, int lane) {
    const float* const* in = (const float* const*)a.in; unsigned char* ws = a.ws;
    int Kd = 0, Nd = 0; bf16* WT = nullptr;
    switch (mat) {
        case MAT_W0IN: Kd = 1024; Nd = 2048; WT = (bf16*)(ws + WS_W0IN); break;
        case MAT_UP0:  Kd = 256;  Nd = 1792; WT = (bf16*)(ws + WS_UP0); break;
        case MAT_WO0:  Kd = 1024; Nd = 1024; WT = (bf16*)(ws + WS_WO0); break;
        case MAT_GU0:  Kd = 1024; Nd = 5632; WT = (bf16*)(ws + WS_GU0); break;
        case MAT_WD0:  Kd = 2816; Nd = 1024; WT = (bf16*)(ws + WS_WD0); break;
        case MAT_W1IN: Kd = 1024; Nd = 3072; WT = (bf16*)(ws + WS_W1IN); break;
        case MAT_WO1:  Kd = 1024; Nd = 1024; WT = (bf16*)(ws + WS_WO1); break;
        case MAT_GU1:  Kd = 1024; Nd = 5632; WT = (bf16*)(ws + WS_GU1); break;
        default:       Kd = 2816; Nd = 1024; WT = (bf16*)(ws + WS_WD1); break;
    }
    const int nblk = Nd / 32, kb = it / nblk, nb = it % nblk, k0 = 256 * kb, n0 = 32 * nb;
    const float* W = in[3]; const float* rsc = nullptr; int ldw = 0, col0 = -1, Ksrc = 0; float csc = 1.0f;
    switch (mat) {
        case MAT_W0IN: W = in[3]; ldw = 1952; Ksrc = 1024; rsc = in[2];
            if (n0 < 1536) { col0 = 416 + n0; if (n0 < 512) csc = C2_64; } else if (n0 < 1792) col0 = n0 - 1536; else if (n0 < 1920) col0 = 256 + (n0 - 1792); else if (n0 < 1952) col0 = 384 + (n0 - 1920);
            break;
        case MAT_UP0:
            if (n0 < 768) { W = in[5]; ldw = 768; Ksrc = 256; rsc = in[4]; col0 = n0; }
            else { W = in[7]; ldw = 1024; Ksrc = 128; rsc = in[6]; const int n1 = n0 - 768;
                if (n1 < 512) { const int tp = n1 >> 8, r = n1 & 255, bj = r >> 7, wc = (r >> 5) & 3; col0 = (4 * tp + wc) * 128 + 32 * bj; }
                else { const int n2 = n1 - 512; col0 = (n2 >> 6) * 128 + 64 + (n2 & 63); } }
            break;
        case MAT_WO0: W = in[10]; ldw = 1024; Ksrc = 1024; col0 = n0; break;
        case MAT_GU0: { const int pn = n0 >> 8, r = n0 & 255; W = (r >> 7) ? in[13] : in[12]; ldw = 2816; Ksrc = 1024; rsc = in[11]; col0 = pn * 128 + (r & 127); } break;
        case MAT_WD0: W = in[14]; ldw = 1024; Ksrc = 2816; col0 = n0; break;
        case MAT_W1IN: W = in[16]; ldw = 3088; Ksrc = 1024; rsc = in[15];
            if (n0 < 2048) { const int base = (n0 >= 1024) ? 1024 : 0, n1 = n0 & 1023, pn = n1 >> 8, r = n1 & 255, bj = r >> 7, wc = (r >> 5) & 3; col0 = base + 64 * (4 * pn + wc) + 32 * bj; }
            else col0 = n0;
            break;
        case MAT_WO1: W = in[20]; ldw = 1024; Ksrc = 1024; col0 = n0; break;
        case MAT_GU1: { const int pn = n0 >> 8, r = n0 & 255; W = (r >> 7) ? in[23] : in[22]; ldw = 2816; Ksrc = 1024; rsc = in[21]; col0 = pn * 128 + (r & 127); } break;
        default: W = in[24]; ldw = 1024; Ksrc = 2816; col0 = n0; break;
    }
    const int ng = lane & 7, ks = lane >> 3;
    int nsub = (col0 < 0) ? 0 : (Ksrc - k0) / 64; nsub = nsub < 0 ? 0 : (nsub > 4 ? 4 : nsub);
    if (col0 < 0) col0 = 0;
    const float* src = W + (size_t)(k0 + 8 * ks) * ldw + col0 + 4 * ng;
    bf16* dst = WT + (size_t)(n0 + 4 * ng) * Kd + k0 + 8 * ks;
    if (rsc) conv_body<true>(src, ldw, rsc + k0 + 8 * ks, csc, dst, Kd, nsub); else conv_body<false>(src, ldw, nullptr, csc, dst, Kd, nsub);
}
__device__ __forceinline__ void p0_prologue(Frame& F, const Args& a) {
    const int gw = F.vcu * NWAVES + F.wave, NGW = F.G * NWAVES;
    constexpr int cnt[NMAT] = {64 * 4, 56 * 1, 32 * 4, 176 * 4, 32 * 11, 96 * 4, 32 * 4, 176 * 4, 32 * 11};
    constexpr int NITEMS = cnt[0] + cnt[1] + cnt[2] + cnt[3] + cnt[4] + cnt[5] + cnt[6] + cnt[7] + cnt[8];
    for (int it = gw; it < NITEMS; it += NGW) {
        int r = it, mat = 0;
#pragma unroll
        for (int m = 0; m < NMAT - 1; ++m) { if (mat == m && r >= cnt[m]) { r -= cnt[m]; mat = m + 1; } }
        conv_task(a, mat, r, F.lane);
    }
    { const float* W = (const float*)a.in[16]; const float* g = (const float*)a.in[15]; bf16* WF = (bf16*)(a.ws + WS_WF);
      for (int i = (F.vcu * NWAVES + F.wave) * 64 + F.lane; i < 16 * 1024; i += F.G * NWAVES * 64) { const int j = i >> 10, k = i & 1023; WF[i] = (bf16)f2bf(W[(size_t)k * 3088 + 3072 + j] * g[k]); } }
    { const int* pos = (const int*)a.in[1]; float* RT = (float*)(a.ws + WS_ROPE);
      for (int i = (F.vcu * NWAVES + F.wave) * 64 + F.lane; i < T * 16; i += F.G * NWAVES * 64) { const int t = i >> 4, k = i & 15;
          const float ang = (float)pos[t] * powf(10000.0f, -(float)k / 16.0f); RT[(size_t)t * 32 + k] = cosf(ang); RT[(size_t)t * 32 + 16 + k] = sinf(ang); } }
    { const float* x = (const float*)a.in[0]; bf16* XB = (bf16*)(a.ws + WS_XB); float* ssq = (float*)(a.ws + WS_SSQX);
      for (int m = gw; m < T; m += NGW) {
          const GAS f32x4* xr = (const GAS f32x4*)(x + (size_t)m * D) + F.lane; f32x4 v[4]; float s = 0.f;
#pragma unroll
          for (int j = 0; j < 4; ++j) { v[j] = __builtin_nontemporal_load(xr + 64 * j); s += (v[j].x * v[j].x + v[j].y * v[j].y) + (v[j].z * v[j].z + v[j].w * v[j].w); }
          s = wave_sum(s);
          GAS unsigned long long* o8 = (GAS unsigned long long*)(XB + (size_t)m * D) + F.lane;
#pragma unroll
          for (int j = 0; j < 4; ++j) o8[64 * j] = (unsigned long long)pk2(v[j].x, v[j].y) | ((unsigned long long)pk2(v[j].z, v[j].w) << 32);
          if (F.lane < 4) ssq[(size_t)m * 4 + F.lane] = (F.lane == 0) ? s : 0.f;
      } }
}

__device__ __forceinline__ float fox_mref(const float* qg, const float* kg, int lane_) {
    int lane = lane_; asm volatile("" : "+v"(lane));
    float a = fabsf(qg[lane]), b = fabsf(kg[lane]);
#pragma unroll
    for (int o = 1; o < 64; o <<= 1) { a = fmaxf(a, __shfl_xor(a, o)); b = fmaxf(b, __shfl_xor(b, o)); }
    return 64.0f * C2_64 * a * b * 1.02f + 0.25f;
}
__device__ __forceinline__ float mla_mref(const float* qg, const float* kg, int lane_) {
    int lane = lane_; asm volatile("" : "+v"(lane));
    float a = fmaxf(fabsf(qg[lane]), fabsf(qg[64 + (lane & 31)])), b = fmaxf(fabsf(kg[lane]), fabsf(kg[64 + (lane & 31)]));
#pragma unroll
    for (int o = 1; o < 64; o <<= 1) { a = fmaxf(a, __shfl_xor(a, o)); b = fmaxf(b, __shfl_xor(b, o)); }
    return 96.0f * C2_MLA * a * b * 1.02f + 0.25f;
}
__device__ __forceinline__ void split3(float x, unsigned& h, unsigned& m, unsigned& l) {
    h = f2bf(x); const float r1 = x - __builtin_bit_cast(float, h << 16); m = f2bf(r1); const float r2 = r1 - __builtin_bit_cast(float, m << 16); l = f2bf(r2);
}
__global__ void __launch_bounds__(NWAVES * 64, 2) mk_fwd(Args args) {
    extern __shared__ __attribute__((aligned(16))) unsigned char lds[];
    Frame F;
    F.lds = (LAS unsigned char*)lds;
    F.MISC = (volatile LAS unsigned*)(F.lds + MISC_OFF);
    F.tid = threadIdx.x; F.lane = F.tid & 63; F.wave = __builtin_amdgcn_readfirstlane(F.tid >> 6);
    F.G = gridDim.x; { const int bx = blockIdx.x; F.vcu = (F.G % 8 == 0) ? (bx % 8) * (F.G / 8) + bx / 8 : bx; }
    unsigned char* ws = args.ws;
    F.ctl = (gu32*)(ws + WS_CTL);
    for (int u = F.tid; u < (LDS_BYTES - LDSCTL_OFF) / 4; u += NWAVES * 64) ((LAS unsigned*)(F.lds + LDSCTL_OFF))[u] = 0u;
    __syncthreads();
    XcdBarrier bar; bar.bar = (unsigned*)(F.ctl + CW_BAR) + args.li * XCD_BAR_WORDS; bar.x = 0; bar.st = nullptr;
    if (N_LAUNCHES == 1) bar = xcd_barrier_post((unsigned*)(F.ctl + CW_BAR) + args.li * XCD_BAR_WORDS, F.MISC + 8);
#define GRID_BAR() do { if (N_LAUNCHES == 1) xcd_barrier(bar); } while (0)
    const int lo = args.ph_lo, hi = args.ph_hi;
#ifndef PHASE_MASK
#define PHASE_MASK 0xffff
#endif
#define IN(k) (((PHASE_MASK >> (k)) & 1) && lo <= (k) && (k) < hi)
#define BOTH(k) (IN(k) && IN((k) + 1))
    const float* const* in = (const float* const*)args.in;
    bf16* XB = (bf16*)(ws + WS_XB); bf16* OB = (bf16*)(ws + WS_O);
    float* SSQX = (float*)(ws + WS_SSQX); float* SSQC = (float*)(ws + WS_SSQC); float* SSQKV = (float*)(ws + WS_SSQKV); float* SSQKR = (float*)(ws + WS_SSQKV + 256 * 1024);
    bf16* PROJ0 = (bf16*)(ws + R_PROJ0); bf16* KNOPE = (bf16*)(ws + R_KNOPE); bf16* HB = (bf16*)(ws + R_H);
    bf16* Q1 = (bf16*)(ws + R_Q1); bf16* K1 = (bf16*)(ws + R_K1); bf16* V1 = (bf16*)(ws + R_V1);
    bf16* QM = (bf16*)((unsigned char*)args.out + DO_QM); bf16* KM = (bf16*)((unsigned char*)args.out + DO_KM); bf16* VM = (bf16*)((unsigned char*)args.out + DO_VM);
    float* LOGF = (float*)(ws + WS_LOGF); float* CT = (float*)(ws + WS_DEC); bf16* QAUG = (bf16*)(ws + WS_QAUG); bf16* KAUG = (bf16*)(ws + WS_KAUG);

    if (IN(0)) { p0_prologue(F, args); if (BOTH(0)) GRID_BAR(); }
    if (IN(1)) {
        pg8::Gemm g{XB, (const bf16*)(ws + WS_W0IN), T, 2048, 1024, 1024, 1 << 30, 0}; pg8::StaticOrder S; S.init(T, 2048, F.G, (int)blockIdx.x);
        pg8::EpiProj0 E{PROJ0, (bf16*)(ws + WS_SBK), (bf16*)(ws + WS_SBV), SSQX, SSQC, SSQKV, SSQKR};
        pg8::gemm_phase<pg8::EpiProj0, pg8::StaticOrder, true>(F.lds + RING_OFF, g, S, E);
        if (BOTH(1)) GRID_BAR();
    }
    if (IN(2)) {
        pg8::Gemm g{PROJ0 + 1536, (const bf16*)(ws + WS_UP0), T, 1792, 256, 2048, 3, 256}; pg8::StaticOrder S; S.init(T, 1792, F.G, (int)blockIdx.x);
        pg8::EpiUp E{QM, KM, VM, SSQC, SSQKV, SSQKR, PROJ0, (const float*)(ws + WS_ROPE), in[9]};
        pg8::gemm_phase<pg8::EpiUp, pg8::StaticOrder, true>(F.lds + RING_OFF, g, S, E);
        if (BOTH(2)) GRID_BAR();
    }
    if (IN(4)) {
        { const float mref = mla_mref(in[8], in[9], F.lane);
          for (int v = F.vcu; v < 256; v += F.G) {
              const int bh = v >> 3, s8 = v & 7, b = bh >> 3, h = bh & 7; const size_t rb = (size_t)b * SEQ;
              att::AttnArgs A{QM + rb * 768 + h * 96, KM + (size_t)bh * 64 * 6144, VM + (size_t)bh * 64 * 4096, OB + rb * 1024 + h * 64, nullptr, nullptr, 768, 768, 512, 1024, 0, mref, (const float*)(ws + WS_ROPE) + rb * 32, in[8]};
              if (__builtin_amdgcn_readfirstlane((int)(mref <= 64.0f))) {
#pragma unroll 1
                  for (int i = 0; i < 2; ++i) att::attn_unit<6, false, true>(A, i == 0 ? s8 : 15 - s8, 0, (char*)lds + RING_OFF);
              } else {
#pragma unroll 1
                  for (int i = 0; i < 2; ++i) att::attn_unit<6, false, false>(A, i == 0 ? s8 : 15 - s8, 0, (char*)lds + RING_OFF);
              }
          } }
        for (int wt = F.vcu; wt < 512; wt += F.G) {
            const int bh = wt >> 4, b = bh >> 3, h = bh & 7, qs = (wt & 15) * 256 + F.wave * 32; const size_t rb = (size_t)b * SEQ;
            att::sb_task(PROJ0 + rb * 2048 + h * 64, (const bf16*)(ws + WS_SBK) + (size_t)bh * 64 * 4096, (const bf16*)(ws + WS_SBV) + (size_t)bh * 64 * 4096, OB + rb * 1024 + 512 + h * 64, qs, (char*)lds + RING_OFF + F.wave * 8192);
        }
        if (BOTH(4)) GRID_BAR();
    }
    if (IN(5)) {
        pg8::Gemm g{OB, (const bf16*)(ws + WS_WO0), T, 1024, 1024, 1024, 1 << 30, 0}; pg8::StaticOrder S; S.init(T, 1024, F.G, (int)blockIdx.x);
        pg8::EpiRes<true, false> E{XB, nullptr, XB, SSQX};
        pg8::gemm_phase<pg8::EpiRes<true, false>, pg8::StaticOrder, false>(F.lds + RING_OFF, g, S, E);
        if (BOTH(5)) GRID_BAR();
    }
    if (IN(6)) {
        pg8::Gemm g{XB, (const bf16*)(ws + WS_GU0), T, 5632, 1024, 1024, 1 << 30, 0}; pg8::HalfTailOrder S; S.init(T, 5632, F.G, (int)blockIdx.x);
        pg8::EpiGU E{HB, SSQX};
        pg8::gemm_phase<pg8::EpiGU, pg8::HalfTailOrder, true>(F.lds + RING_OFF, g, S, E);
        if (BOTH(6)) GRID_BAR();
    }
    if (IN(7)) {
        pg8::Gemm g{HB, (const bf16*)(ws + WS_WD0), T, 1024, 2816, 2816, 1 << 30, 0}; pg8::StaticOrder S; S.init(T, 1024, F.G, (int)blockIdx.x);
        pg8::EpiRes<true, false> E{XB, nullptr, XB, SSQX};
        pg8::gemm_phase<pg8::EpiRes<true, false>, pg8::StaticOrder, false>(F.lds + RING_OFF, g, S, E);
        if (BOTH(7)) GRID_BAR();
    }
    if (IN(8)) {
        {
          const bf16* WF = (const bf16*)(ws + WS_WF); const float* fb = in[17];
          const int fr = F.lane & 15, fq = F.lane >> 4, kh = F.wave & 1, pr = F.wave >> 1;
          LAS f32x4* xch = (LAS f32x4*)(F.lds + RING_OFF);
          for (int rg0 = F.vcu * 4; rg0 < T / 16; rg0 += F.G * 4) {
              const int rg = rg0 + pr;
              const bf16* ap = XB + (size_t)(rg * 16 + fr) * 1024 + 8 * fq + 512 * kh; const bf16* bp = WF + (size_t)fr * 1024 + 8 * fq + 512 * kh;
              pg8::bf16x8 av[16], bv[16];
#pragma unroll
              for (int kk = 0; kk < 16; ++kk) { av[kk] = *(const pg8::bf16x8*)(ap + 32 * kk); bv[kk] = *(const pg8::bf16x8*)(bp + 32 * kk); }
              pg8::f32x4 c = {0.f, 0.f, 0.f, 0.f};
#pragma unroll
              for (int kk = 0; kk < 16; ++kk) c = __builtin_amdgcn_mfma_f32_16x16x32_bf16(av[kk], bv[kk], c, 0, 0, 0);
              if (kh) xch[pr * 64 + F.lane] = c;
              __syncthreads();
              if (!kh) {
                  c += xch[pr * 64 + F.lane];
                  const int row0 = rg * 16 + 4 * fq, b = row0 / SEQ, s0 = row0 % SEQ; const float bias = fb[fr]; f32x4 lf;
#pragma unroll
                  for (int r = 0; r < 4; ++r) { const float xx = c[r] * pg8::rs4(SSQX, row0 + r, 1.0f / 1024.0f) + bias; lf[r] = fminf(xx, 0.f) - log1pf(expf(-fabsf(xx))); }
                  float* dst = LOGF + ((size_t)(b * 16 + fr)) * SEQ + s0;
                  asm volatile("global_store_dwordx4 %0, %1, off sc1" :: "v"(dst), "v"(lf) : "memory");
              }
              asm volatile("s_waitcnt vmcnt(0)" ::: "memory");
              __syncthreads();
              if (F.tid == 0) __hip_atomic_fetch_add((unsigned*)(F.ctl + CW_LOGF + 16 * ((rg0 * 16) / SEQ)), 4u, __ATOMIC_RELAXED, __HIP_MEMORY_SCOPE_AGENT);
          } }
        pg8::Gemm g{XB, (const bf16*)(ws + WS_W1IN), T, 3072, 1024, 1024, 1 << 30, 0}; pg8::StaticOrder S; S.init(T, 3072, F.G, (int)blockIdx.x);
        pg8::EpiProj1 E{Q1, K1, V1, SSQX, in[18], in[19], C2_64, F.lds + RING_OFF + pg8::GAIN_LDS_OFF};
        pg8::gemm_phase<pg8::EpiProj1, pg8::StaticOrder, true>(F.lds + RING_OFF, g, S, E);
    }
    if (IN(9)) {
        LAS float* wsum = (LAS float*)(F.lds + RING_OFF); const float mref9 = fox_mref(in[18], in[19], F.lane);
        for (int u = F.vcu; u < 256; u += F.G) {
            const int sq = u >> 2, part = u & 3, s0 = part * 1024 + F.tid * 2; const float* lf = LOGF + (size_t)sq * SEQ;
            if (BOTH(8)) {
                if (F.tid == 0) { unsigned* cw = (unsigned*)(F.ctl + CW_LOGF + 16 * (sq >> 4)); unsigned sp = 0;
                    while (__hip_atomic_load(cw, __ATOMIC_RELAXED, __HIP_MEMORY_SCOPE_AGENT) < (unsigned)(SEQ / 16)) { __builtin_amdgcn_s_sleep(1); if (++sp > (1u << 22)) break; }
                    __builtin_amdgcn_fence(__ATOMIC_ACQUIRE, "agent"); }
                __syncthreads();
            }
            float pre = 0.f;
            for (int q = 0; q < part; ++q) { const float2 t2 = *(const float2*)(lf + q * 1024 + F.tid * 2); pre += t2.x + t2.y; }
            pre = wave_sum(pre);
            const float2 me = *(const float2*)(lf + s0); const float v0 = me.x, v1 = me.x + me.y;
            float inc = v1;
#pragma unroll
            for (int o = 1; o < 64; o <<= 1) { const float t = __shfl_up(inc, o); if (F.lane >= o) inc += t; }
            if (F.lane == 63) { wsum[F.wave] = inc; wsum[8 + F.wave] = pre; }
            __syncthreads();
            float basev = inc - v1;
            for (int w = 0; w < 8; ++w) { basev += wsum[8 + w]; if (w < F.wave) basev += wsum[w]; }
#pragma unroll
            for (int i = 0; i < 2; ++i) { const float c2 = (basev + (i ? v1 : v0)) * LOG2E; unsigned a0, a1, a2, b0, b1, b2; split3(c2 - mref9, a0, a1, a2); split3(-c2, b0, b1, b2);
                const size_t ro = ((size_t)sq * SEQ + s0 + i) * 8;
                *(v4u*)(QAUG + ro) = (v4u){a0 | (a1 << 16), a2 | 0x3F800000u, 0x3F803F80u, 0u};
                *(v4u*)(KAUG + ro) = (v4u){0x3F803F80u, 0x3F80u | (b0 << 16), b1 | (b2 << 16), 0u};
                if (((s0 + i) & 63) == 63) CT[sq * 64 + ((s0 + i) >> 6)] = c2; }
            __syncthreads();
        }
        if (BOTH(9)) GRID_BAR();
    }
    if (IN(10)) {
        static_assert(att::Lay<6>::LDS_BYTES <= RING_BYTES && att::Lay<5, true>::LDS_BYTES <= RING_BYTES, "attention LDS");
        const float mref = fox_mref(in[18], in[19], F.lane);
        for (;;) {
            if (F.tid == 0) F.MISC[16] = __hip_atomic_fetch_add((unsigned*)(F.ctl + CW_Q10), 1u, __ATOMIC_RELAXED, __HIP_MEMORY_SCOPE_AGENT);
            __syncthreads();
            const unsigned u = F.MISC[16];
            __syncthreads();
            if (u >= 1024u) break;
            const int qb = 15 - (int)(u >> 6), bh = (int)(u & 63u), b = bh >> 4, h = bh & 15; const size_t rb = (size_t)b * SEQ;
            att::AttnArgs A{Q1 + rb * 1024 + h * 64, K1 + (size_t)bh * 64 * 4096, V1 + (size_t)bh * 64 * 4096, OB + rb * 1024 + h * 64, QAUG + (size_t)bh * SEQ * 8, KAUG + (size_t)bh * SEQ * 8, 1024, 1024, 1024, 1024, 8, mref, nullptr, nullptr};
            const float c2prev = (qb == 0) ? 0.f : CT[bh * 64 + 4 * qb - 1];
            const bool skip = (F.lane < 4 * qb) && (c2prev - CT[bh * 64 + F.lane] < -136.0f);
            const unsigned long long keep = ~__ballot(skip);
            int tb = (int)__builtin_ctzll(keep) & ~1; tb = tb > 4 * qb ? 4 * qb : tb; tb = __builtin_amdgcn_readfirstlane(tb);
            att::attn_unit<5, true>(A, qb, tb, (char*)lds + RING_OFF);
        }
        if (BOTH(10)) GRID_BAR();
    }
    if (IN(11)) {
        pg8::Gemm g{OB, (const bf16*)(ws + WS_WO1), T, 1024, 1024, 1024, 1 << 30, 0}; pg8::StaticOrder S; S.init(T, 1024, F.G, (int)blockIdx.x);
        pg8::EpiRes<true, false> E{XB, nullptr, XB, SSQX};
        pg8::gemm_phase<pg8::EpiRes<true, false>, pg8::StaticOrder, false>(F.lds + RING_OFF, g, S, E);
        if (BOTH(11)) GRID_BAR();
    }
    if (IN(12)) {
        pg8::Gemm g{XB, (const bf16*)(ws + WS_GU1), T, 5632, 1024, 1024, 1 << 30, 0}; pg8::HalfTailOrder S; S.init(T, 5632, F.G, (int)blockIdx.x);
        pg8::EpiGU E{HB, SSQX};
        pg8::gemm_phase<pg8::EpiGU, pg8::HalfTailOrder, true>(F.lds + RING_OFF, g, S, E);
        if (BOTH(12)) GRID_BAR();
    }
    if (IN(13)) {
        pg8::Gemm g{HB, (const bf16*)(ws + WS_WD1), T, 1024, 2816, 2816, 1 << 30, 0}; pg8::StaticOrder S; S.init(T, 1024, F.G, (int)blockIdx.x);
        pg8::EpiRes<true, true> E{XB, args.out, nullptr, nullptr};
        pg8::gemm_phase<pg8::EpiRes<true, true>, pg8::StaticOrder, false>(F.lds + RING_OFF, g, S, E);
    }
#undef IN
#undef BOTH
}

extern "C" void kernel_launch(void* const* d_in, const int* in_sizes, int n_in, void* d_out, int out_size, void* d_ws, size_t ws_size, hipStream_t stream) {
    static int grid = 0;
    if (grid == 0) {
        if (n_in != 25 || in_sizes[0] != T * D || out_size != T * D || ws_size < WS_END) { fprintf(stderr, "kernel_launch: unexpected shapes (n_in %d, in0 %d, out %d, ws %zu)\n", n_in, n_in > 0 ? in_sizes[0] : -1, out_size, ws_size); grid = -1; return; }
        int dev = 0, cus = 0, per_cu = 0;
        if (hipGetDevice(&dev) != hipSuccess || hipDeviceGetAttribute(&cus, hipDeviceAttributeMultiprocessorCount, dev) != hipSuccess) { grid = -1; return; }
        if (hipFuncSetAttribute((const void*)mk_fwd, hipFuncAttributeMaxDynamicSharedMemorySize, LDS_BYTES) != hipSuccess) { fprintf(stderr, "kernel_launch: hipFuncSetAttribute failed\n"); grid = -1; return; }
        if (hipOccupancyMaxActiveBlocksPerMultiprocessor(&per_cu, (const void*)mk_fwd, NWAVES * 64, LDS_BYTES) != hipSuccess || per_cu < 1) { fprintf(stderr, "kernel_launch: occupancy query says %d blocks per CU\n", per_cu); per_cu = 1; }
        (void)hipGetLastError();
        grid = cus;
    }
    if (grid < 0) return;
    if (hipMemsetAsync((char*)d_ws + WS_CTL, 0, CTL_ZERO_BYTES, stream) != hipSuccess) return;
    Args a{};
    for (int i = 0; i < 25; ++i) a.in[i] = d_in[i];
    a.out = (float*)d_out; a.ws = (unsigned char*)d_ws;
#if defined(PROBE_PHASE)
    { int li = 0; a.ph_lo = 0; a.ph_hi = PROBE_PHASE + 1; a.li = li++; hipLaunchKernelGGL(mk_fwd, dim3(grid), dim3(NWAVES * 64), LDS_BYTES, stream, a);
      for (int r = 0; r < PROBE_REPS - 1; ++r) { a.ph_lo = PROBE_PHASE; a.ph_hi = PROBE_PHASE + 1; a.li = li++; hipLaunchKernelGGL(mk_fwd, dim3(grid), dim3(NWAVES * 64), LDS_BYTES, stream, a); }
      a.ph_lo = PROBE_PHASE; a.ph_hi = NPHASE; a.li = li++; hipLaunchKernelGGL(mk_fwd, dim3(grid), dim3(NWAVES * 64), LDS_BYTES, stream, a); }
#else
    if (N_LAUNCHES == 1) { a.ph_lo = 0; a.ph_hi = NPHASE; hipLaunchKernelGGL(mk_fwd, dim3(grid), dim3(NWAVES * 64), LDS_BYTES, stream, a); }
    else for (int p = 0; p < NPHASE; ++p) { a.ph_lo = p; a.ph_hi = p + 1; hipLaunchKernelGGL(mk_fwd, dim3(grid), dim3(NWAVES * 64), LDS_BYTES, stream, a); }
#endif
}
```

Measured before the change: 1.010 ms.

## Batch several GEMM, attention-scheduling and epilogue micro-optimizations across the fused kernel

Several changes are bundled. The residual GEMM epilogue now preloads the residual base into the accumulators before the K loop and stores 16-byte vectors. Cross-lane reductions use permlane swaps instead of shuffles, and a K-tile count split shortens the MLA up-projection for the rope column blocks. The FFN gate/up GEMM uses a narrower group-M swizzle. FoX attention prefetches its next work item inside the attention unit and reads the decay table from LDS. LDS wait counts are relaxed, and the weight-prep loop is partitioned contiguously per workgroup. The intent is to overlap latency and cut atomics and global traffic, at the cost of more registers and subtle correctness risk around the work ticket and the partial LDS waits.

```diff
diff --git a/kernel.hip b/kernel.hip
--- a/kernel.hip
+++ b/kernel.hip
@@ -38,15 +38,15 @@
 __host__ __device__ __forceinline__ int perm32(int rho) { const int n = rho >> 4, i = rho & 15; return 8 * (i >> 2) + 4 * n + (i & 3); }
 
 struct Unit { int pm, pn, half; };
-struct Gemm { const bf16_t* A; const bf16_t* Bt; int M, N, K, lda, split_pn, split_off; };
+struct Gemm { const bf16_t* A; const bf16_t* Bt; int M, N, K, lda, split_pn, split_off; int split_nt = 0; };
 
 struct StaticOrder {
-    int nM, nN, nwg, G, c;
-    __host__ __device__ void init(int M, int N, int G_, int c_) { nM = M / BM; nN = N / BM; nwg = nM * nN; G = G_; c = c_; }
+    int nM, nN, nwg, G, c, wgm;
+    __host__ __device__ void init(int M, int N, int G_, int c_, int wgm_ = WGM) { nM = M / BM; nN = N / BM; nwg = nM * nN; G = G_; c = c_; wgm = wgm_; }
     __host__ __device__ bool next(int i, Unit& u) const {
         const long L = (long)i * G + c; if (L >= nwg) return false;
         int wgid = (int)L; { const int q = nwg / NXCD, r = nwg % NXCD, xcd = wgid % NXCD, off = wgid / NXCD; wgid = (xcd < r ? xcd * (q + 1) : r * (q + 1) + (xcd - r) * q) + off; }
-        const int nig = WGM * nN, gid = wgid / nig, fm = gid * WGM, gsz = (nM - fm) < WGM ? (nM - fm) : WGM;
+        const int nig = wgm * nN, gid = wgid / nig, fm = gid * wgm, gsz = (nM - fm) < wgm ? (nM - fm) : wgm;
         u.pm = fm + ((wgid % nig) % gsz); u.pn = (wgid % nig) / gsz; u.half = 0; return true;
     }
 };
@@ -61,7 +61,14 @@
     }
 };
 
-__device__ __forceinline__ unsigned cvt_pk_bf16(float lo, float hi) { unsigned r; asm volatile("v_cvt_pk_bf16_f32 %0, %1, %2" : "=v"(r) : "v"(lo), "v"(hi)); return r; }
+typedef float f32x2_c __attribute__((ext_vector_type(2))); typedef __bf16 bf16x2_c __attribute__((ext_vector_type(2)));
+__device__ __forceinline__ unsigned cvt_pk_bf16(float lo, float hi) { f32x2_c v = {lo, hi}; bf16x2_c b = __builtin_convertvector(v, bf16x2_c); return __builtin_bit_cast(unsigned, b); }
+__device__ __forceinline__ float quad_sum(float x) {
+    const auto a = __builtin_amdgcn_permlane32_swap(__builtin_bit_cast(unsigned, x), __builtin_bit_cast(unsigned, x), false, false);
+    const float y = __builtin_bit_cast(float, (unsigned)a[0]) + __builtin_bit_cast(float, (unsigned)a[1]);
+    const auto b = __builtin_amdgcn_permlane16_swap(__builtin_bit_cast(unsigned, y), __builtin_bit_cast(unsigned, y), false, false);
+    return __builtin_bit_cast(float, (unsigned)b[0]) + __builtin_bit_cast(float, (unsigned)b[1]);
+}
 __device__ __forceinline__ float dot4(f32x4 v) { return (v[0] * v[0] + v[1] * v[1]) + (v[2] * v[2] + v[3] * v[3]); }
 __device__ __forceinline__ float rs16(const float* ssq, int row, float invD) {
     const f32x4* p = (const f32x4*)(ssq + (size_t)row * 16); const f32x4 a = p[0], b = p[1], c = p[2], d = p[3];
@@ -115,15 +122,15 @@
                 const int row = row0 + ai * HALF + m * 16; const float rs = rsv[m];
                 float part[2];
 #pragma unroll
-                for (int bj = 0; bj < 2; ++bj) { const f32x4 v0 = acc[ai][bj][m][0] * rs, v1 = acc[ai][bj][m][1] * rs; part[bj] = dot4(v0) + dot4(v1);
+                for (int bj = 0; bj < 2; ++bj) { const f32x4 v0 = acc[ai][bj][m][0] * rs, v1 = acc[ai][bj][m][1] * rs; part[bj] = 0.f; if (u.pn >= 6) part[bj] = dot4(v0) + dot4(v1);
                     if (u.pn == 2 || u.pn == 3) { const int cc = (u.pn - 2) * 256 + bj * HALF + wc * 32 + 8 * fq, hd = cc >> 6, ch = (cc & 63) >> 3;
                         st16(SBK + ((size_t)((row >> 12) * 8 + hd) * 64 + ((row & 4095) >> 6)) * 4096 + (size_t)ch * 512 + (size_t)(row & 63) * 8, pack8(v0, v1)); }
                     else if (u.pn == 4 || u.pn == 5) { const int cc = (u.pn - 4) * 256 + bj * HALF + wc * 32 + 8 * fq;
                         st16(SBV + vimg_off((row >> 12) * 8 + (cc >> 6), row & 4095, cc & 63), pack8(v0, v1)); }
                     else st16(O + (size_t)row * 2048 + col0 + bj * HALF, pack8(v0, v1)); }
-                if (u.pn == 6 || u.pn == 7) { float p = (u.pn == 6) ? part[0] + part[1] : part[0]; p += __shfl_xor(p, 16); p += __shfl_xor(p, 32);
+                if (u.pn == 6 || u.pn == 7) { float p = (u.pn == 6) ? part[0] + part[1] : part[0]; p = quad_sum(p);
                     if (fq == 0) ((u.pn == 6) ? ssq_cq : ssq_ckv)[(size_t)row * 4 + wc] = p;
-                    if (u.pn == 7 && wc == 0) { float p1 = part[1]; p1 += __shfl_xor(p1, 16); p1 += __shfl_xor(p1, 32); if (fq == 0) ssq_kr[row] = p1; } }
+                    if (u.pn == 7 && wc == 0) { float p1 = part[1]; p1 = quad_sum(p1); if (fq == 0) ssq_kr[row] = p1; } }
             }
     }
 };
@@ -158,7 +165,7 @@
                 for (int m = (aim & 1) * 2; m < (aim & 1) * 2 + 2; ++m) {
                     const int row = row0 + ai * HALF + m * 16; const float rs = rsv[ai * 4 + m];
                     float ss = (dot4(acc[ai][0][m][0]) + dot4(acc[ai][0][m][1])) + (dot4(acc[ai][1][m][0]) + dot4(acc[ai][1][m][1]));
-                    ss += __shfl_xor(ss, 16); ss += __shfl_xor(ss, 32);
+                    ss = quad_sum(ss);
                     const float hr = __builtin_amdgcn_rsqf((ss * rs * rs + kr[m]) * (1.0f / 96.0f) + 1e-6f), f = hr * rs;
                     bf16_t* kd = KM + ((size_t)((row >> 12) * 8 + head) * 64 + ((row & 4095) >> 6)) * 6144 + (size_t)(row & 63) * 8;
 #pragma unroll
@@ -189,34 +196,43 @@
 };
 template <bool BASE_BF16, bool FINAL>
 struct EpiRes {
-    static constexpr bool PERM = false, AFTER_DRAIN = true, SSQ_LDS = false, SPLIT = false;
+    static constexpr bool PERM = true, AFTER_DRAIN = true, SSQ_LDS = false, SPLIT = false;
     static constexpr int S0 = 0, S1 = 0;
     const void* base; float* out; bf16_t* XB; float* ssq;
+    __device__ __forceinline__ void preload(u32x4 (&braw)[2][4][2], const Unit& u, int wr, int wc) const {
+        static_assert(BASE_BF16, "the residual base is the bf16 stream");
+        int t = threadIdx.x; asm volatile("" : "+v"(t)); const int fr = t & 15, fq = (t >> 4) & 3;
+        const int row0 = u.pm * BM + wr * 64 + fr, col0 = u.pn * BM + wc * 32 + 8 * fq;
+#pragma unroll
+        for (int ai = 0; ai < 2; ++ai)
+#pragma unroll
+            for (int m = 0; m < 4; ++m) { const size_t off = (size_t)(row0 + ai * HALF + m * 16) * 1024 + col0;
+#pragma unroll
+                for (int bj = 0; bj < 2; ++bj) braw[ai][m][bj] = *(const u32x4*)((const bf16_t*)base + off + bj * HALF); }
+    }
+    __device__ __forceinline__ void unpack(f32x4 (&acc)[2][2][4][2], const u32x4 (&braw)[2][4][2]) const {
+#pragma unroll
+        for (int ai = 0; ai < 2; ++ai)
+#pragma unroll
+            for (int m = 0; m < 4; ++m)
+#pragma unroll
+                for (int bj = 0; bj < 2; ++bj) { const u32x4 w = braw[ai][m][bj];
+                    acc[ai][bj][m][0] = (f32x4){__builtin_bit_cast(float, w.x << 16), __builtin_bit_cast(float, w.x & 0xffff0000u), __builtin_bit_cast(float, w.y << 16), __builtin_bit_cast(float, w.y & 0xffff0000u)};
+                    acc[ai][bj][m][1] = (f32x4){__builtin_bit_cast(float, w.z << 16), __builtin_bit_cast(float, w.z & 0xffff0000u), __builtin_bit_cast(float, w.w << 16), __builtin_bit_cast(float, w.w & 0xffff0000u)}; }
+    }
     __device__ __forceinline__ void fused(const f32x4 (&acc)[2][2][4][2], const Unit& u, int wr, int wc, int fr_, int fq_, PG8_LAS unsigned char* lds, int tid) const {
         int fr = fr_, fq = fq_; asm volatile("" : "+v"(fr), "+v"(fq));
-        const int row0 = u.pm * BM + wr * 64 + fr, col0 = u.pn * BM + wc * 32 + 4 * fq;
+        const int row0 = u.pm * BM + wr * 64 + fr, col0 = u.pn * BM + wc * 32 + 8 * fq;
         PG8_LAS float* P = (PG8_LAS float*)lds;
 #pragma unroll
         for (int ai = 0; ai < 2; ++ai) {
-            f32x4 b[4][2][2];
-#pragma unroll
-            for (int m = 0; m < 4; ++m) { const size_t off = (size_t)(row0 + ai * HALF + m * 16) * 1024 + col0;
-#pragma unroll
-                for (int bj = 0; bj < 2; ++bj)
-#pragma unroll
-                    for (int n = 0; n < 2; ++n) {
-                        if (BASE_BF16) { const u32x2 w = *(const u32x2*)((const bf16_t*)base + off + bj * HALF + n * 16);
-                            b[m][bj][n] = (f32x4){__builtin_bit_cast(float, w.x << 16), __builtin_bit_cast(float, w.x & 0xffff0000u), __builtin_bit_cast(float, w.y << 16), __builtin_bit_cast(float, w.y & 0xffff0000u)}; }
-                        else b[m][bj][n] = __builtin_nontemporal_load((const f32x4*)((const float*)base + off + bj * HALF + n * 16)); } }
 #pragma unroll
             for (int m = 0; m < 4; ++m) { const size_t off = (size_t)(row0 + ai * HALF + m * 16) * 1024 + col0; float p = 0.f;
 #pragma unroll
-                for (int bj = 0; bj < 2; ++bj)
-#pragma unroll
-                    for (int n = 0; n < 2; ++n) { const f32x4 x = b[m][bj][n] + acc[ai][bj][m][n];
-                        if (FINAL) __builtin_nontemporal_store(x, (f32x4*)(out + off + bj * HALF + n * 16));
-                        else { p += dot4(x); u32x2 w; w.x = cvt_pk_bf16(x[0], x[1]); w.y = cvt_pk_bf16(x[2], x[3]); st8(XB + off + bj * HALF + n * 16, w); } }
-                if (!FINAL) { p += __shfl_xor(p, 16); p += __shfl_xor(p, 32); if (fq == 0) P[(ai * HALF + wr * 64 + m * 16 + fr) * 4 + wc] = p; } }
+                for (int bj = 0; bj < 2; ++bj) { const f32x4 x0 = acc[ai][bj][m][0], x1 = acc[ai][bj][m][1];
+                    if (FINAL) { *(f32x4*)(out + off + bj * HALF) = x0; *(f32x4*)(out + off + bj * HALF + 4) = x1; }
+                    else { p += dot4(x0) + dot4(x1); st16(XB + off + bj * HALF, pack8(x0, x1)); } }
+                if (!FINAL) { p = quad_sum(p); if (fq == 0) P[(ai * HALF + wr * 64 + m * 16 + fr) * 4 + wc] = p; } }
         }
         if (!FINAL) {
             asm volatile("s_waitcnt lgkmcnt(0)" ::: "memory"); __builtin_amdgcn_s_barrier(); asm volatile("" ::: "memory");
@@ -277,7 +293,7 @@
                 for (int m = 0; m < 4; ++m) {
                     const int row = row0 + ai * HALF + m * 16; const float rs = rsv[m];
                     float ss2 = (dot4(acc[ai][0][m][0]) + dot4(acc[ai][0][m][1])) + (dot4(acc[ai][1][m][0]) + dot4(acc[ai][1][m][1]));
-                    ss2 += __shfl_xor(ss2, 16); ss2 += __shfl_xor(ss2, 32);
+                    ss2 = quad_sum(ss2);
                     const float f = rs * __builtin_amdgcn_rsqf(ss2 * (rs * rs) * (1.0f / 64.0f) + 1e-6f);
                     const size_t kimg = ((size_t)((row >> 12) * 16 + head) * 64 + ((row & 4095) >> 6)) * 4096 + (size_t)(row & 63) * 8;
 #pragma unroll
@@ -297,12 +313,12 @@
 };
 
 __device__ __forceinline__ void stage4(const void* b0, const void* b0q, const void* b1, const void* b1q, unsigned v0, unsigned d0, unsigned d1) {
-    asm volatile(""
-                 "s_mov_b32 m0, %5\n\ts_nop 0\n\tglobal_load_lds_dwordx4 %0, %1\n\t"
-                 "s_mov_b32 m0, %6\n\ts_nop 0\n\tglobal_load_lds_dwordx4 %0, %2\n\t"
-                 "s_mov_b32 m0, %7\n\ts_nop 0\n\tglobal_load_lds_dwordx4 %0, %3\n\t"
-                 "s_mov_b32 m0, %8\n\ts_nop 0\n\tglobal_load_lds_dwordx4 %0, %4"
-                 :: "v"(v0), "s"(b0), "s"(b0q), "s"(b1), "s"(b1q), "s"(d0), "s"(d0 + 8192u), "s"(d1), "s"(d1 + 8192u) : "memory");
+    unsigned long long t0;
+    asm volatile("s_mov_b32 m0, %6\n\ts_mov_b64 %0, %2\n\tglobal_load_lds_dwordx4 %1, %0\n\t"
+                 "s_mov_b32 m0, %7\n\ts_nop 0\n\tglobal_load_lds_dwordx4 %1, %3\n\t"
+                 "s_mov_b32 m0, %8\n\ts_nop 0\n\tglobal_load_lds_dwordx4 %1, %4\n\t"
+                 "s_mov_b32 m0, %9\n\ts_nop 0\n\tglobal_load_lds_dwordx4 %1, %5"
+                 : "=&s"(t0) : "v"(v0), "s"(b0), "s"(b0q), "s"(b1), "s"(b1q), "s"(d0), "s"(d0 + 8192u), "s"(d1), "s"(d1 + 8192u) : "memory");
 }
 __device__ __forceinline__ void stage1(const void* b0, unsigned v0, unsigned d0) {
     asm volatile("s_nop 4\n\ts_mov_b32 m0, %2\n\ts_nop 0\n\tglobal_load_lds_dwordx4 %0, %1" :: "v"(v0), "s"(b0), "s"(d0) : "memory");
@@ -310,7 +326,8 @@
 template <class Epi, class Sched, bool ALIGN_EPI>
 __device__ __forceinline__ void gemm_phase(PG8_LAS unsigned char* lds, const Gemm g, const Sched& S, const Epi& E) {
     const int tid = threadIdx.x, wid = __builtin_amdgcn_readfirstlane(tid >> 6), lane = tid & 63, wr = wid >> 2, wc = wid & 3, fr = lane & 15, fq = lane >> 4;
-    const int K = g.K, nt = K / BK, lda = g.lda;
+    const int K = g.K, ntf = K / BK, lda = g.lda;
+#define PG8_NT(u) ((g.split_nt > 0 && (u).pn >= g.split_pn) ? g.split_nt : ntf)
     unsigned voffA, voffB;
     { int R, C; stage_rc(tid * 16, R, C); const int Rb = Epi::PERM ? ((R & ~31) + perm32(R & 31)) : R;
         voffA = (unsigned)(R * lda + C) * 2u; voffB = (unsigned)(Rb * K + C) * 2u; }
@@ -342,10 +359,13 @@
     if constexpr (!Epi::AFTER_DRAIN) E.init_lds(lds, tid);
     f32x4 acc[2][2][4][2];
     bf16x8 At[4][2], B0[2][2], B1[2][2];
+    u32x4 braw[Epi::AFTER_DRAIN ? 2 : 1][4][2];
+    if constexpr (Epi::AFTER_DRAIN) E.preload(braw, cur, wr, wc);
     const char* cA = PG8_ABASE(cur); const char* cB = PG8_BBASE(cur);
     PG8_STAGE2(PG8_SB(0, 0), cB, PG8_SB(0, 1), cB + hstepB, voffB); PG8_STAGE2(PG8_SA(0, 0), cA, PG8_SA(0, 1), cA + hstepA, voffA);
     if (wr == 1) PG8_BAR;
     PG8_WAIT_V(2); PG8_BAR;
+    if constexpr (Epi::AFTER_DRAIN) E.unpack(acc, braw);
     PG8_STAGE2(PG8_SB(1, 0), cB + kstep, PG8_SB(1, 1), cB + hstepB + kstep, voffB);
     PG8_WAIT_V(4); PG8_BAR;
 #define PG8_ITER(FA, ZF, t) do { \
@@ -355,13 +375,14 @@
             const char* b3 = b2 + kstep; \
             PG8_LDB(B0, 0, 0); PG8_LDB(B1, 0, 1); PG8_SCHED; PG8_LDA(At, 0, 0); \
             if constexpr (FA) { wait_v<8 + 1 + Epi::S0 + Epi::S1>(); } else { PG8_STAGE2(PG8_SA(1, 0), a1, PG8_SA(1, 1), a1 + hstepA, voffA); PG8_WAIT_V(8); } \
-            PG8_WAIT_L(0); PG8_BAR; PG8_MMA(0, 0, At, B0, ZF); PG8_MMA(0, 1, At, B1, ZF); PG8_BAR; PG8_SCHED; \
+            PG8_WAIT_L(4); PG8_BAR;     \
+            PG8_MMA(0, 0, At, B0, ZF); PG8_MMA(0, 1, At, B1, ZF); PG8_BAR; PG8_SCHED; \
             PG8_LDA(At, 0, 1); PG8_STAGE2(PG8_SB(0, 0), b2, PG8_SB(0, 1), b2 + hstepB, voffB); \
             if constexpr (FA) { wait_v<6 + 1 + Epi::S1>(); } else PG8_WAIT_V(6); \
             PG8_WAIT_L(0); PG8_BAR; if (cur.half == 0) { PG8_MMA(1, 0, At, B0, ZF); PG8_MMA(1, 1, At, B1, ZF); } PG8_BAR; PG8_SCHED; \
             PG8_LDB(B0, 1, 0); PG8_LDB(B1, 1, 1); PG8_SCHED; PG8_LDA(At, 1, 0); PG8_STAGE2(PG8_SA(0, 0), a2, PG8_SA(0, 1), a2 + hstepA, voffA); \
             if constexpr (FA) { wait_v<8 + 1 + Epi::S1>(); } else PG8_WAIT_V(8); \
-            PG8_WAIT_L(0); PG8_BAR; PG8_MMA(0, 0, At, B0, false); PG8_MMA(0, 1, At, B1, false); PG8_BAR; PG8_SCHED; \
+            PG8_WAIT_L(4); PG8_BAR; PG8_MMA(0, 0, At, B0, false); PG8_MMA(0, 1, At, B1, false); PG8_BAR; PG8_SCHED; \
             PG8_LDA(At, 1, 1); PG8_STAGE2(PG8_SB(1, 0), b3, PG8_SB(1, 1), b3 + hstepB, voffB); \
             if constexpr (Epi::SPLIT) { \
                   \
@@ -373,11 +394,12 @@
             const char* sb = (const char*)(E.ssq_src(cur) + (size_t)(cur.pm * BM + (cur.half == 2 ? HALF : 0) + wc * 64) * 4); \
             unsigned l16 = threadIdx.x; asm volatile("" : "+v"(l16)); l16 = (l16 & 63u) * 16u;     \
             stage1(sb, l16, ldsu + SSQ_LDS_OFF + (ui & 1) * SSQ_LDS_BYTES + wc * 1024); } } while (0)
+    int nt = PG8_NT(cur);
     constexpr bool PRE = !Epi::AFTER_DRAIN;
     bool has_next = Epi::AFTER_DRAIN ? false : S.next(1, nxt);
     const char* nA = has_next ? PG8_ABASE(nxt) : cA; const char* nB = has_next ? PG8_BBASE(nxt) : cB;
     PG8_SSQ_DMA();
-    PG8_ITER(false, true, 0);
+    if constexpr (Epi::AFTER_DRAIN) PG8_ITER(false, false, 0); else PG8_ITER(false, true, 0);
     for (;;) {
         for (int t = 2; t < nt; t += 2) PG8_ITER(false, false, t);
         if constexpr (PRE) { if (has_next) { PG8_STAGE2(PG8_SA(1, 0), nA + kstep, PG8_SA(1, 1), nA + kstep + hstepA, voffA); } }
@@ -385,7 +407,7 @@
         if constexpr (!Epi::AFTER_DRAIN) { if constexpr (!Epi::SPLIT) E.template half<0>(acc, cur, wr, wc, fr, fq, lds + SSQ_LDS_OFF + (ui & 1) * SSQ_LDS_BYTES);
                                            E.template half<1>(acc, cur, wr, wc, fr, fq, lds + SSQ_LDS_OFF + (ui & 1) * SSQ_LDS_BYTES); }
         if (!has_next) break;
-        cur = nxt; cA = nA; cB = nB; ++ui;
+        cur = nxt; cA = nA; cB = nB; ++ui; nt = PG8_NT(cur);
         if constexpr (ALIGN_EPI) { if (wr == 1) PG8_BAR; }
         has_next = Epi::AFTER_DRAIN ? false : S.next(ui + 1, nxt);
         nA = has_next ? PG8_ABASE(nxt) : cA; nB = has_next ? PG8_BBASE(nxt) : cB;
@@ -399,6 +421,7 @@
     PG8_BAR;
     if constexpr (Epi::AFTER_DRAIN) E.fused(acc, cur, wr, wc, fr, fq, lds, tid);
 #undef PG8_ABASE
+#undef PG8_NT
 #undef PG8_BBASE
 #undef PG8_SA
 #undef PG8_SB
@@ -473,8 +496,8 @@
 #pragma unroll
     for (int r = 0; r < 16; ++r) { const int kv = kb + (r & 3) + 8 * (r >> 2); if (kv > qrel) p0[r] = NEG; if (kv + 32 > qrel) p1[r] = NEG; }
 }
-__device__ __forceinline__ void glds16(const void* sbase, unsigned voff, unsigned lds_dst) { unsigned keep;
-    asm volatile("s_nop 4\n\ts_mov_b32 %0, m0\n\ts_mov_b32 m0, %3\n\ts_nop 0\n\tglobal_load_lds_dwordx4 %1, %2\n\ts_mov_b32 m0, %0" : "=&s"(keep) : "v"(voff), "s"(sbase), "s"(lds_dst) : "memory"); }
+__device__ __forceinline__ void glds16(const void* sbase, unsigned voff, unsigned lds_dst) { unsigned long long t;
+    asm volatile("s_mov_b32 m0, %3\n\ts_mov_b64 %0, %2\n\tglobal_load_lds_dwordx4 %1, %0" : "=&s"(t) : "v"(voff), "s"(sbase), "s"(lds_dst) : "memory"); }
 __device__ __forceinline__ const char* uni_ptr(const void* p) { const unsigned long long v = (unsigned long long)p; const unsigned lo = __builtin_amdgcn_readfirstlane((unsigned)v), hi = __builtin_amdgcn_readfirstlane((unsigned)(v >> 32));
     return (const char*)(((unsigned long long)hi << 32) | lo); }
 typedef float f32x2_t __attribute__((ext_vector_type(2))); typedef __bf16 bf16x2_t __attribute__((ext_vector_type(2)));
@@ -568,7 +591,7 @@
 #pragma unroll
         for (int d0 = 0; d0 < 2; ++d0) Op[(size_t)(qs + crow(r, hi)) * 1024 + 32 * d0 + r32] = (bf16)f2bf(o[d0][r]);
 }
-struct AttnArgs { const bf16* Q; const bf16* K; const bf16* V; bf16* O; const bf16* QA; const bf16* KA; int ldq, ldk, ldv, ldo, lda; float mref; const float* RT; const float* qn; };
+struct AttnArgs { const bf16* Q; const bf16* K; const bf16* V; bf16* O; const bf16* QA; const bf16* KA; int ldq, ldk, ldv, ldo, lda; float mref; const float* RT; const float* qn; unsigned* qhead; volatile LAS unsigned* tick; };
 template <int KS, bool FOX = false> struct Lay { static constexpr int KSLOTB = FOX ? (2 * KS - 1) * 1024 : KS * 2048, LDS_K = 0, LDS_V = NSLOT * KSLOTB, LDS_WS = LDS_V + NSLOT * VSLOTB, LDS_OST = LDS_WS + NW * 256, LDS_BYTES = LDS_OST + NW * 4096; };
 
 template <int KS, bool FOX, bool NOSUB = false>
@@ -701,6 +724,8 @@
         STEP(pB0, pB1, pA0, pA1, t, (t + 3 < NT), (t + 1 < NT), (t + 1 < NT));     ENDW(t);     ROT();
         STEP(pA0, pA1, pB0, pB1, t + 1, (t + 4 < NT), (t + 2 < NT), (t + 2 < NT)); ENDW(t + 1); ROT();
     }
+    unsigned ntk_ = 0u;
+    if constexpr (FOX) { if (threadIdx.x == 0) ntk_ = gridDim.x + __hip_atomic_fetch_add(A.qhead, 1u, __ATOMIC_RELAXED, __HIP_MEMORY_SCOPE_AGENT); }
     STEP(pB0, pB1, pA0, pA1, NT - 1, false, false, false);
     { float sacc = pB0[0] + pB0[1];
 #pragma unroll
@@ -736,6 +761,7 @@
       asm volatile("s_waitcnt lgkmcnt(0)" ::: "memory");
 #pragma unroll
       for (int i = 0; i < 4; ++i) { const int row = i * 8 + (lane >> 3), ch = lane & 7; const u32x4 v = *(const u32x4*)(stg + row * 64 + ch * 8); pg8::st16(Ow + (long)row * A.ldo + ch * 8, v); } }
+    if constexpr (FOX) { if (threadIdx.x == 0) A.tick[0] = ntk_; }
     asm volatile("s_waitcnt lgkmcnt(0)\n\ts_barrier" ::: "memory");
 #undef DMA_K
 #undef DMA_V
@@ -880,7 +906,9 @@
     const int gw = F.vcu * NWAVES + F.wave, NGW = F.G * NWAVES;
     constexpr int cnt[NMAT] = {64 * 4, 56 * 1, 32 * 4, 176 * 4, 32 * 11, 96 * 4, 32 * 4, 176 * 4, 32 * 11};
     constexpr int NITEMS = cnt[0] + cnt[1] + cnt[2] + cnt[3] + cnt[4] + cnt[5] + cnt[6] + cnt[7] + cnt[8];
-    for (int it = gw; it < NITEMS; it += NGW) {
+    const int per_wg = (NITEMS + F.G - 1) / F.G;
+    for (int j = F.wave; j < per_wg; j += NWAVES) {
+        const int it = F.vcu * per_wg + j; if (it >= NITEMS) break;
         int r = it, mat = 0;
 #pragma unroll
         for (int m = 0; m < NMAT - 1; ++m) { if (mat == m && r >= cnt[m]) { r -= cnt[m]; mat = m + 1; } }
@@ -957,7 +985,8 @@
         if (BOTH(1)) GRID_BAR();
     }
     if (IN(2)) {
-        pg8::Gemm g{PROJ0 + 1536, (const bf16*)(ws + WS_UP0), T, 1792, 256, 2048, 3, 256}; pg8::StaticOrder S; S.init(T, 1792, F.G, (int)blockIdx.x);
+        pg8::Gemm g{PROJ0 + 1536, (const bf16*)(ws + WS_UP0), T, 1792, 256, 2048, 3, 256, 2};
+        pg8::StaticOrder S; S.init(T, 1792, F.G, (int)blockIdx.x);
         pg8::EpiUp E{QM, KM, VM, SSQC, SSQKV, SSQKR, PROJ0, (const float*)(ws + WS_ROPE), in[9]};
         pg8::gemm_phase<pg8::EpiUp, pg8::StaticOrder, true>(F.lds + RING_OFF, g, S, E);
         if (BOTH(2)) GRID_BAR();
@@ -966,7 +995,7 @@
         { const float mref = mla_mref(in[8], in[9], F.lane);
           for (int v = F.vcu; v < 256; v += F.G) {
               const int bh = v >> 3, s8 = v & 7, b = bh >> 3, h = bh & 7; const size_t rb = (size_t)b * SEQ;
-              att::AttnArgs A{QM + rb * 768 + h * 96, KM + (size_t)bh * 64 * 6144, VM + (size_t)bh * 64 * 4096, OB + rb * 1024 + h * 64, nullptr, nullptr, 768, 768, 512, 1024, 0, mref, (const float*)(ws + WS_ROPE) + rb * 32, in[8]};
+              att::AttnArgs A{QM + rb * 768 + h * 96, KM + (size_t)bh * 64 * 6144, VM + (size_t)bh * 64 * 4096, OB + rb * 1024 + h * 64, nullptr, nullptr, 768, 768, 512, 1024, 0, mref, (const float*)(ws + WS_ROPE) + rb * 32, in[8], nullptr, nullptr};
               if (__builtin_amdgcn_readfirstlane((int)(mref <= 64.0f))) {
 #pragma unroll 1
                   for (int i = 0; i < 2; ++i) att::attn_unit<6, false, true>(A, i == 0 ? s8 : 15 - s8, 0, (char*)lds + RING_OFF);
@@ -988,7 +1017,7 @@
         if (BOTH(5)) GRID_BAR();
     }
     if (IN(6)) {
-        pg8::Gemm g{XB, (const bf16*)(ws + WS_GU0), T, 5632, 1024, 1024, 1 << 30, 0}; pg8::HalfTailOrder S; S.init(T, 5632, F.G, (int)blockIdx.x);
+        pg8::Gemm g{XB, (const bf16*)(ws + WS_GU0), T, 5632, 1024, 1024, 1 << 30, 0}; pg8::HalfTailOrder S; S.init(T, 5632, F.G, (int)blockIdx.x, 4);
         pg8::EpiGU E{HB, SSQX};
         pg8::gemm_phase<pg8::EpiGU, pg8::HalfTailOrder, true>(F.lds + RING_OFF, g, S, E);
         if (BOTH(6)) GRID_BAR();
@@ -1065,16 +1094,19 @@
     if (IN(10)) {
         static_assert(att::Lay<6>::LDS_BYTES <= RING_BYTES && att::Lay<5, true>::LDS_BYTES <= RING_BYTES, "attention LDS");
         const float mref = fox_mref(in[18], in[19], F.lane);
+        LAS float* ctl_ = (LAS float*)(F.lds + RING_OFF + 98304);
+        static_assert(att::Lay<5, true>::LDS_BYTES <= 98304 && 98304 + 16384 <= RING_BYTES, "decay table copy");
+        for (int i2 = F.tid; i2 < 1024; i2 += NWAVES * 64) ((LAS f32x4*)ctl_)[i2] = ((const f32x4*)CT)[i2];
+        __syncthreads();
+        if (F.tid == 0) F.MISC[16] = (unsigned)F.vcu;
+        __syncthreads();
         for (;;) {
-            if (F.tid == 0) F.MISC[16] = __hip_atomic_fetch_add((unsigned*)(F.ctl + CW_Q10), 1u, __ATOMIC_RELAXED, __HIP_MEMORY_SCOPE_AGENT);
-            __syncthreads();
             const unsigned u = F.MISC[16];
-            __syncthreads();
             if (u >= 1024u) break;
             const int qb = 15 - (int)(u >> 6), bh = (int)(u & 63u), b = bh >> 4, h = bh & 15; const size_t rb = (size_t)b * SEQ;
-            att::AttnArgs A{Q1 + rb * 1024 + h * 64, K1 + (size_t)bh * 64 * 4096, V1 + (size_t)bh * 64 * 4096, OB + rb * 1024 + h * 64, QAUG + (size_t)bh * SEQ * 8, KAUG + (size_t)bh * SEQ * 8, 1024, 1024, 1024, 1024, 8, mref, nullptr, nullptr};
-            const float c2prev = (qb == 0) ? 0.f : CT[bh * 64 + 4 * qb - 1];
-            const bool skip = (F.lane < 4 * qb) && (c2prev - CT[bh * 64 + F.lane] < -136.0f);
+            att::AttnArgs A{Q1 + rb * 1024 + h * 64, K1 + (size_t)bh * 64 * 4096, V1 + (size_t)bh * 64 * 4096, OB + rb * 1024 + h * 64, QAUG + (size_t)bh * SEQ * 8, KAUG + (size_t)bh * SEQ * 8, 1024, 1024, 1024, 1024, 8, mref, nullptr, nullptr, (unsigned*)(F.ctl + CW_Q10), F.MISC + 16};
+            const float c2prev = (qb == 0) ? 0.f : ctl_[bh * 64 + 4 * qb - 1];
+            const bool skip = (F.lane < 4 * qb) && (c2prev - ctl_[bh * 64 + F.lane] < -136.0f);
             const unsigned long long keep = ~__ballot(skip);
             int tb = (int)__builtin_ctzll(keep) & ~1; tb = tb > 4 * qb ? 4 * qb : tb; tb = __builtin_amdgcn_readfirstlane(tb);
             att::attn_unit<5, true>(A, qb, tb, (char*)lds + RING_OFF);
@@ -1088,7 +1120,7 @@
         if (BOTH(11)) GRID_BAR();
     }
     if (IN(12)) {
-        pg8::Gemm g{XB, (const bf16*)(ws + WS_GU1), T, 5632, 1024, 1024, 1 << 30, 0}; pg8::HalfTailOrder S; S.init(T, 5632, F.G, (int)blockIdx.x);
+        pg8::Gemm g{XB, (const bf16*)(ws + WS_GU1), T, 5632, 1024, 1024, 1 << 30, 0}; pg8::HalfTailOrder S; S.init(T, 5632, F.G, (int)blockIdx.x, 4);
         pg8::EpiGU E{HB, SSQX};
         pg8::gemm_phase<pg8::EpiGU, pg8::HalfTailOrder, true>(F.lds + RING_OFF, g, S, E);
         if (BOTH(12)) GRID_BAR();
```

Result: faster. 984.1 us (-2.6%).
